# Kernel tuning notes

Hardware: AMD Instinct MI355X
Metric: run time of the kernel (lower is better)

## Reference

```python
"""Hybrid bidirectional encoder layer: parallel differential-attention and Fourier-mixing branches merged by per-channel sigmoid gates, followed by a squared-ReLU MLP.

Inputs:  x_prompt (BATCH, SEQ, D_MODEL), x_sample (DEC_BATCH, DEC_SEQ, D_MODEL), per-layer weights stacked on a leading DEPTH axis.
Outputs: (y_prompt (BATCH, SEQ, D_MODEL), y_sample (DEC_BATCH, DEC_SEQ, D_MODEL)).
"""
import math
import jax, jax.numpy as jnp
from jax import lax

D_MODEL = 1024
BATCH = 16
SEQ = 2048
DEPTH = 1
DEC_BATCH = 8
DEC_SEQ = 2048

N_HEADS = 8
HEAD_DIM = 64
V_HEAD_DIM = 2 * HEAD_DIM
QK_WIDTH = 2 * N_HEADS * HEAD_DIM
V_WIDTH = N_HEADS * V_HEAD_DIM
N_FOURIER_GROUPS = 4
FOURIER_GROUP = 128
FOURIER_WIDTH = N_FOURIER_GROUPS * FOURIER_GROUP
IN_WIDTH = 2 * QK_WIDTH + V_WIDTH + FOURIER_WIDTH
N_BRANCHES = 2
D_FF = 4 * D_MODEL
ROPE_THETA = 10000.0
Q_BLOCK = 128
EPS = 1e-6
LAMBDA_STD = 0.1


def rmsnorm(x, g):
    xf = x.astype(jnp.float32)
    y = xf * lax.rsqrt(jnp.mean(xf * xf, axis=-1, keepdims=True) + EPS)
    return (y * g.astype(jnp.float32)).astype(x.dtype)


def rope(x):
    S, Dh = x.shape[2], x.shape[3]
    half = Dh // 2
    freqs = ROPE_THETA ** (-jnp.arange(half, dtype=jnp.float32) * 2.0 / Dh)
    ang = jnp.arange(S, dtype=jnp.float32)[:, None] * freqs[None, :]
    cos, sin = jnp.cos(ang), jnp.sin(ang)
    xf = x.astype(jnp.float32)
    x1, x2 = xf[..., :half], xf[..., half:]
    out = jnp.concatenate([x1 * cos - x2 * sin, x2 * cos + x1 * sin], axis=-1)
    return out.astype(x.dtype)


def diff_attention(q, k, v, lam):
    B, H2, S, Dh = q.shape
    nb = S // Q_BLOCK
    qb = q.reshape(B, H2, nb, Q_BLOCK, Dh).transpose(2, 0, 1, 3, 4)
    scale = Dh ** -0.5

    def block(qblk):
        s = jnp.einsum('bhqd,bhkd->bhqk', qblk, k, preferred_element_type=jnp.float32) * scale
        p = jax.nn.softmax(s, axis=-1).reshape(B, N_HEADS, 2, Q_BLOCK, S)
        a = p[:, :, 0] - lam * p[:, :, 1]
        return jnp.einsum('bhqk,bhkd->bhqd', a.astype(v.dtype), v)

    o = lax.map(block, qb)
    return o.transpose(1, 2, 0, 3, 4).reshape(B, N_HEADS, S, V_HEAD_DIM)


def encoder_layer(x, lambda_init, g_mix, w_in, g_q, g_k, lam_q1, lam_k1, lam_q2, lam_k2,
                  g_sub, w_attn_br, w_four_br, w_gate, b_gate, w_out, g_mlp, w_up, w_down):
    B, S, _ = x.shape
    h = rmsnorm(x, g_mix)
    proj = h @ w_in
    q, k, v, f = jnp.split(proj, [QK_WIDTH, 2 * QK_WIDTH, 2 * QK_WIDTH + V_WIDTH], axis=-1)

    q = rmsnorm(q.reshape(B, S, 2 * N_HEADS, HEAD_DIM), g_q).transpose(0, 2, 1, 3)
    k = rmsnorm(k.reshape(B, S, 2 * N_HEADS, HEAD_DIM), g_k).transpose(0, 2, 1, 3)
    q, k = rope(q), rope(k)
    v = v.reshape(B, S, N_HEADS, V_HEAD_DIM).transpose(0, 2, 1, 3)
    lam = (jnp.exp(jnp.sum(lam_q1.astype(jnp.float32) * lam_k1.astype(jnp.float32)))
           - jnp.exp(jnp.sum(lam_q2.astype(jnp.float32) * lam_k2.astype(jnp.float32)))
           + lambda_init)
    o = diff_attention(q, k, v, lam)
    o = rmsnorm(o, g_sub) * (1.0 - lambda_init)
    o = o.transpose(0, 2, 1, 3).reshape(B, S, V_WIDTH)
    attn_out = o @ w_attn_br

    fg = f.reshape(B, S, N_FOURIER_GROUPS, FOURIER_GROUP).astype(jnp.float32)
    fr = jnp.real(jnp.fft.fft2(fg, axes=(1, 3), norm='ortho')).astype(x.dtype)
    four_out = fr.reshape(B, S, FOURIER_WIDTH) @ w_four_br

    gates = jax.nn.sigmoid((h @ w_gate + b_gate).astype(jnp.float32)).astype(x.dtype)
    gates = gates.reshape(B, S, N_BRANCHES, D_MODEL)
    mixed = gates[:, :, 0] * attn_out + gates[:, :, 1] * four_out
    x = x + mixed @ w_out

    h2 = rmsnorm(x, g_mlp)
    u = jnp.square(jax.nn.relu(h2 @ w_up))
    return x + u @ w_down


def setup_inputs(seed: int = 0) -> dict:
    key = jax.random.key(seed)
    ks = jax.random.split(key, 20)
    f32 = jnp.float32

    def nrm(k, shape, scale):
        return jax.random.normal(k, shape, f32) * scale

    def gain(k, shape):
        return 1.0 + 0.02 * jax.random.normal(k, shape, f32)

    L = DEPTH
    return {
        "x_prompt": jax.random.normal(ks[0], (BATCH, SEQ, D_MODEL), f32),
        "x_sample": jax.random.normal(ks[1], (DEC_BATCH, DEC_SEQ, D_MODEL), f32),
        "g_mix": gain(ks[2], (L, D_MODEL)),
        "w_in": nrm(ks[3], (L, D_MODEL, IN_WIDTH), D_MODEL ** -0.5),
        "g_q": gain(ks[4], (L, HEAD_DIM)),
        "g_k": gain(ks[5], (L, HEAD_DIM)),
        "lam_q1": nrm(ks[6], (L, HEAD_DIM), LAMBDA_STD),
        "lam_k1": nrm(ks[7], (L, HEAD_DIM), LAMBDA_STD),
        "lam_q2": nrm(ks[8], (L, HEAD_DIM), LAMBDA_STD),
        "lam_k2": nrm(ks[9], (L, HEAD_DIM), LAMBDA_STD),
        "g_sub": gain(ks[10], (L, V_HEAD_DIM)),
        "w_attn_br": nrm(ks[11], (L, V_WIDTH, D_MODEL), V_WIDTH ** -0.5),
        "w_four_br": nrm(ks[12], (L, FOURIER_WIDTH, D_MODEL), FOURIER_WIDTH ** -0.5),
        "w_gate": nrm(ks[13], (L, D_MODEL, N_BRANCHES * D_MODEL), D_MODEL ** -0.5),
        "b_gate": nrm(ks[14], (L, N_BRANCHES * D_MODEL), 0.02),
        "w_out": nrm(ks[15], (L, D_MODEL, D_MODEL), D_MODEL ** -0.5),
        "g_mlp": gain(ks[16], (L, D_MODEL)),
        "w_up": nrm(ks[17], (L, D_MODEL, D_FF), D_MODEL ** -0.5),
        "w_down": nrm(ks[18], (L, D_FF, D_MODEL), D_FF ** -0.5),
    }


def reference(x_prompt, x_sample, g_mix, w_in, g_q, g_k, lam_q1, lam_k1, lam_q2, lam_k2,
              g_sub, w_attn_br, w_four_br, w_gate, b_gate, w_out, g_mlp, w_up, w_down):
    yp, ys = x_prompt, x_sample
    for l in range(DEPTH):
        lambda_init = 0.8 - 0.6 * math.exp(-0.3 * l)
        params = (g_mix[l], w_in[l], g_q[l], g_k[l], lam_q1[l], lam_k1[l], lam_q2[l], lam_k2[l],
                  g_sub[l], w_attn_br[l], w_four_br[l], w_gate[l], b_gate[l], w_out[l],
                  g_mlp[l], w_up[l], w_down[l])
        yp = encoder_layer(yp, lambda_init, *params)
        ys = encoder_layer(ys, lambda_init, *params)
    return (yp, ys)
```

## Files before the change

kernel.hip:

```cpp
#include <hip/hip_runtime.h>
#include <hip/hip_cooperative_groups.h>
#include <hip/hip_bf16.h>
#include <cstdio>
#include <cstdint>
namespace cg = cooperative_groups;

#ifndef MK_N_LAUNCHES
#define MK_N_LAUNCHES 1
#endif

#ifndef REP_P0
#define REP_P0 1
#endif
#ifndef REP_P1A
#define REP_P1A 1
#endif
#ifndef REP_P1B
#define REP_P1B 1
#endif
#ifndef REP_DFT
#define REP_DFT 1
#endif
#ifndef REP_P3
#define REP_P3 1
#endif
#ifndef REP_P5
#define REP_P5 1
#endif
#define LAS __attribute__((address_space(3)))
#define GAS __attribute__((address_space(1)))
typedef unsigned short bf16_t;
typedef short bf16x8 __attribute__((ext_vector_type(8)));
typedef float f32x4 __attribute__((ext_vector_type(4)));
typedef float f32x2 __attribute__((ext_vector_type(2)));
typedef float f32x16 __attribute__((ext_vector_type(16)));
typedef unsigned u32x4 __attribute__((ext_vector_type(4)));
typedef unsigned u32x2 __attribute__((ext_vector_type(2)));
typedef short s16x4 __attribute__((ext_vector_type(4)));
typedef __bf16 bf16x2_t __attribute__((ext_vector_type(2)));

constexpr int DM = 1024, SEQ = 2048, NBATCH = 24, NB_PROMPT = 16, M = NBATCH * SEQ;
constexpr int NH = 8, HD = 64, FF = 4096, FW = 512;
constexpr int N1 = 5120;
constexpr float EPS = 1e-6f;
constexpr float LAMBDA_INIT = 0.2f;
constexpr float C2 = 0.125f * 1.4426950408889634f;

constexpr size_t MiB = 1u << 20;
constexpr size_t WS_CTL = 0;
constexpr size_t WS_SSQ = 1 * MiB;
constexpr size_t WS_WUP = 2 * MiB, WS_WDN = 10 * MiB;
constexpr size_t WS_XB = 18 * MiB;
constexpr size_t WS_QO = 114 * MiB;
constexpr size_t WS_K = 210 * MiB;
constexpr size_t WS_V = 306 * MiB;
constexpr size_t WS_FT = 402 * MiB;
constexpr size_t WS_W1 = 450 * MiB;
constexpr size_t WS_DFT = 461 * MiB;
constexpr size_t WS_WMIX = 477 * MiB;
constexpr size_t WS_WOUT = 481 * MiB;
constexpr size_t WS_ROPE = 483 * MiB;
constexpr size_t WS_U = 114 * MiB;
constexpr size_t WS_WMIX2 = 498 * MiB;
constexpr size_t WS_END = 502 * MiB;

constexpr int RING_BYTES = 131072;
constexpr int LDS_BYTES = 147456;

namespace pg8 {
constexpr int BM = 256, BK = 64, HALF = 128, HTB = HALF * BK * 2, NXCD = 8, WGM = 8;
__host__ __device__ __forceinline__ int lds_byte(int r, int c) { const int st = (r >> 4) * 2 + (c >> 5), rr = r & 15, cc = c & 31, ob = rr * 64 + cc * 2; return st * 1024 + (ob ^ (((ob >> 9) & 1) << 5)); }
__host__ __device__ __forceinline__ void stage_rc(int b, int& R, int& C) { const int st = b / 1024, sb = b % 1024, swz = sb ^ (((sb >> 9) & 1) << 5); R = (st >> 1) * 16 + swz / 64; C = (st & 1) * 32 + (swz % 64) / 2; }
__host__ __device__ __forceinline__ int perm32(int rho) { const int n = rho >> 4, i = rho & 15; return 8 * (i >> 2) + 4 * n + (i & 3); }

struct Unit { int pm, pn, pb; };
struct Gemm { const bf16_t* A; const bf16_t* Bt; int lda, ldb, K; size_t bsA, bsB; const bf16_t* A2; int ksplit; int hB, tB, adiv; const bf16_t* Bt2 = nullptr; };

struct StaticOrder {
    int nM, nN, nwg, G, c;
    __device__ void init(int nM_, int nN_, int nB_, int G_, int c_) { nM = nM_; nN = nN_; nwg = nM_ * nN_ * nB_; G = G_; c = c_; }
    __device__ bool next(int i, Unit& u) const {
        const long L = (long)i * G + c; if (L >= nwg) return false;
        int wgid = (int)L; { const int q = nwg / NXCD, r = nwg % NXCD, xcd = wgid % NXCD, off = wgid / NXCD; wgid = (xcd < r ? xcd * (q + 1) : r * (q + 1) + (xcd - r) * q) + off; }
        const int per = nM * nN; u.pb = wgid / per; const int id = wgid % per;
        const int nig = WGM * nN, gid = id / nig, fm = gid * WGM, gsz = (nM - fm) < WGM ? (nM - fm) : WGM;
        u.pm = fm + ((id % nig) % gsz); u.pn = (id % nig) / gsz; return true;
    }
};

__device__ __forceinline__ unsigned cvt_pk_bf16(float lo, float hi) { f32x2 v = {lo, hi}; bf16x2_t b = __builtin_convertvector(v, bf16x2_t); return __builtin_bit_cast(unsigned, b); }
__device__ __forceinline__ u32x4 pack8(const f32x4 a, const f32x4 b) { u32x4 w; w.x = cvt_pk_bf16(a[0], a[1]); w.y = cvt_pk_bf16(a[2], a[3]); w.z = cvt_pk_bf16(b[0], b[1]); w.w = cvt_pk_bf16(b[2], b[3]); return w; }
__device__ __forceinline__ void unpack8(const u32x4 w, f32x4& a, f32x4& b) {
    a[0] = __uint_as_float(w.x << 16); a[1] = __uint_as_float(w.x & 0xffff0000u); a[2] = __uint_as_float(w.y << 16); a[3] = __uint_as_float(w.y & 0xffff0000u);
    b[0] = __uint_as_float(w.z << 16); b[1] = __uint_as_float(w.z & 0xffff0000u); b[2] = __uint_as_float(w.w << 16); b[3] = __uint_as_float(w.w & 0xffff0000u); }

__device__ __forceinline__ float quad_sum(float v) {
    auto a = __builtin_amdgcn_permlane16_swap(__float_as_uint(v), __float_as_uint(v), false, false); v = __uint_as_float(a[0]) + __uint_as_float(a[1]);
    auto b = __builtin_amdgcn_permlane32_swap(__float_as_uint(v), __float_as_uint(v), false, false); return __uint_as_float(b[0]) + __uint_as_float(b[1]); }
typedef f32x4 Acc[2][2][4][2];

template <class Epi, bool ALIGN_EPI, bool SPLITA>
__device__ __forceinline__ void gemm_phase(LAS unsigned char* lds, const Gemm g, const StaticOrder& S, const Epi& E) {
    int tid = threadIdx.x; asm volatile("" : "+v"(tid));
    const int wid = __builtin_amdgcn_readfirstlane(tid >> 6), lane = tid & 63, wr = wid >> 2, wc = wid & 3, fr = lane & 15, fq = lane >> 4;
    const int K = g.K, nt = K / BK;
    unsigned voffA[2], voffB[2];
#pragma unroll
    for (int i = 0; i < 2; ++i) { int R, C; stage_rc(tid * 16 + i * 8192, R, C); const int Rb = (R & ~31) + perm32(R & 31);
        voffA[i] = (unsigned)(R * g.lda + C) * 2u; voffB[i] = (unsigned)(Rb * g.ldb + C) * 2u; }
    const size_t kstep = (size_t)(BK * 2);
    const size_t hstepA = (size_t)HALF * g.lda * 2, hstepB = (size_t)g.hB * g.ldb * 2;
    const size_t tstepA = 2 * hstepA, tstepB = (size_t)g.tB * g.ldb * 2;
    [[maybe_unused]] unsigned voffAm[2] = {0u, 0u};
    if constexpr (SPLITA) {
#pragma unroll
        for (int i = 0; i < 2; ++i) { int R, C; stage_rc(tid * 16 + i * 8192, R, C); voffAm[i] = (unsigned)((HALF - 1 - R) * g.lda + C) * 2u; }
    }
    auto kofs = [&](int t) -> size_t { if constexpr (Epi::KBLK) return (size_t)(t >> 2) * (BM * BM * 2) + (size_t)(t & 3) * kstep; else return (size_t)t * kstep; };
    auto mirrored = [&](const Unit& u) -> bool { return SPLITA && (u.pm & 4) != 0; };
    auto baseA1 = [&](const Unit& u) -> const char* {
        if (SPLITA && (u.pm & 4)) return (const char*)g.A + ((size_t)(u.pm & ~7) * BM + (size_t)(2048 - BM * (u.pm & 7) - (HALF - 1))) * g.lda * 2;
        if constexpr (Epi::KBLK) return (const char*)g.A + (size_t)u.pm * ((size_t)BM * g.K * 2);
        return (const char*)g.A + (size_t)u.pm * tstepA + (size_t)(u.pb / g.adiv) * g.bsA * 2; };
    auto kofsB = [&](int t) -> size_t { if constexpr (Epi::KBLKB) return (size_t)(t >> 2) * (BM * BM * 2) + (size_t)(t & 3) * kstep; else return (size_t)t * kstep; };
    auto baseB = [&](const Unit& u) -> const char* {
        if constexpr (Epi::KBLKB) return (const char*)g.Bt + (size_t)u.pn * ((size_t)BM * g.K * 2);
        return (const char*)((SPLITA && (u.pm & 4)) ? g.Bt2 : g.Bt) + (size_t)u.pn * tstepB + (size_t)u.pb * g.bsB * 2; };
    const unsigned ldsw = (unsigned)wid * 1024u;
    const int aoff = lds_byte(wr * 64 + fr, fq * 8), boff = lds_byte(wc * 32 + fr, fq * 8);
#define PG8_SA(b, h) (((b) * 2 + (h)) * HTB)
#define PG8_SB(b, h) ((4 + (b) * 2 + (h)) * HTB)
#define PG8_STAGE(bufoff, gbase, voff) do { _Pragma("unroll") for (int _i = 0; _i < 2; ++_i) \
        __builtin_amdgcn_global_load_lds((const unsigned*)((const char*)(gbase) + (voff)[_i]), (LAS unsigned*)(lds + (bufoff) + ldsw + _i * 8192), 16, 0, 0); } while (0)
#define PG8_LDA(dst, b, h) do { _Pragma("unroll") for (int m = 0; m < 4; ++m) _Pragma("unroll") for (int k = 0; k < 2; ++k) dst[m][k] = *(const LAS bf16x8*)(lds + PG8_SA(b, h) + aoff + m * 2048 + k * 1024); } while (0)
#define PG8_LDB(dst, b, h) do { _Pragma("unroll") for (int n = 0; n < 2; ++n) _Pragma("unroll") for (int k = 0; k < 2; ++k) dst[n][k] = *(const LAS bf16x8*)(lds + PG8_SB(b, h) + boff + n * 2048 + k * 1024); } while (0)
#define PG8_MMA(ai, bj, At, Bt) do { __builtin_amdgcn_s_setprio(1); _Pragma("unroll") for (int m = 0; m < 4; ++m) _Pragma("unroll") for (int n = 0; n < 2; ++n) _Pragma("unroll") for (int k = 0; k < 2; ++k) \
        acc[ai][bj][m][n] = __builtin_amdgcn_mfma_f32_16x16x32_bf16(Bt[n][k], At[m][k], acc[ai][bj][m][n], 0, 0, 0); __builtin_amdgcn_s_setprio(0); } while (0)
#define PG8_WAIT_V(n) asm volatile("s_waitcnt vmcnt(" #n ")" ::: "memory")
#define PG8_WAIT_L(n) asm volatile("s_waitcnt lgkmcnt(" #n ")" ::: "memory")
#define PG8_BAR __builtin_amdgcn_s_barrier()
#define PG8_SCHED __builtin_amdgcn_sched_barrier(0)
    Unit cur, nxt; int ui = 0;
    if (!S.next(0, cur)) return;
    Acc acc;
#pragma unroll
    for (int a = 0; a < 2; ++a)
#pragma unroll
        for (int b = 0; b < 2; ++b)
#pragma unroll
            for (int m = 0; m < 4; ++m)
#pragma unroll
                for (int n = 0; n < 2; ++n) acc[a][b][m][n] = (f32x4){0.f, 0.f, 0.f, 0.f};
    bf16x8 At[4][2], B0[2][2], B1[2][2];
    const char* cA = baseA1(cur); const char* cB = baseB(cur);
    const char* cA2 = SPLITA ? (const char*)g.A2 + (size_t)cur.pm * tstepA : cA;
    bool mirC = mirrored(cur);
    { const unsigned vo[2] = {mirC ? voffAm[0] : voffA[0], mirC ? voffAm[1] : voffA[1]}; const char* cAh = mirC ? cA - hstepA : cA + hstepA;
      PG8_STAGE(PG8_SB(0, 0), cB, voffB); PG8_STAGE(PG8_SB(0, 1), cB + hstepB, voffB); PG8_STAGE(PG8_SA(0, 0), cA, vo); PG8_STAGE(PG8_SA(0, 1), cAh, vo);
      if (wr == 1) PG8_BAR;
      PG8_WAIT_V(2); PG8_BAR;
      PG8_STAGE(PG8_SB(1, 0), cB + kstep, voffB); PG8_STAGE(PG8_SA(1, 0), cA + kofs(1), vo); PG8_STAGE(PG8_SB(1, 1), cB + hstepB + kstep, voffB); }
    PG8_WAIT_V(6); PG8_BAR;
    for (;;) {
        const bool has_next = S.next(ui + 1, nxt);
        const char* nA = has_next ? baseA1(nxt) : cA;
        const char* nB = has_next ? baseB(nxt) : cB;
        const bool mirN = has_next ? mirrored(nxt) : mirC;
        for (int t = 0; t < nt; t += 2) {
            const bool last = (t == nt - 2);
            if constexpr (Epi::MIDK) { if (t == g.ksplit) E.mid(acc, cur, wr, wc, fr, fq); }
            const char *a1, *a2;
            if constexpr (SPLITA) {
                a1 = (t + 1 < g.ksplit) ? cA + (size_t)(t + 1) * kstep : cA2 + (size_t)(t + 1 - g.ksplit) * kstep;
                a2 = last ? nA : ((t + 2 < g.ksplit) ? cA + (size_t)(t + 2) * kstep : cA2 + (size_t)(t + 2 - g.ksplit) * kstep);
            } else { a1 = cA + kofs(t + 1); a2 = last ? nA : cA + kofs(t + 2); }
            const char* b2 = last ? nB : cB + kofsB(t + 2);
            const char* a3 = a2 + kstep; const char* b3 = b2 + kstep;
            const bool m1 = SPLITA && mirC && (t + 1 < g.ksplit), m2 = SPLITA && (last ? mirN : (mirC && (t + 2 < g.ksplit)));
            const unsigned vo1[2] = {m1 ? voffAm[0] : voffA[0], m1 ? voffAm[1] : voffA[1]}, vo2[2] = {m2 ? voffAm[0] : voffA[0], m2 ? voffAm[1] : voffA[1]};
            const char* a1h = m1 ? a1 - hstepA : a1 + hstepA; const char* a2h = m2 ? a2 - hstepA : a2 + hstepA;
            PG8_LDB(B0, 0, 0); PG8_LDB(B1, 0, 1); PG8_SCHED; PG8_LDA(At, 0, 0); PG8_STAGE(PG8_SA(1, 1), a1h, vo1);
            PG8_WAIT_V(8); PG8_WAIT_L(0); PG8_BAR; PG8_MMA(0, 0, At, B0); PG8_MMA(0, 1, At, B1); PG8_BAR; PG8_SCHED;
            PG8_LDA(At, 0, 1); PG8_STAGE(PG8_SB(0, 0), b2, voffB); PG8_STAGE(PG8_SB(0, 1), b2 + hstepB, voffB); PG8_STAGE(PG8_SA(0, 0), a2, vo2);
            PG8_WAIT_V(8); PG8_WAIT_L(0); PG8_BAR; PG8_MMA(1, 0, At, B0); PG8_MMA(1, 1, At, B1); PG8_BAR; PG8_SCHED;
            PG8_LDB(B0, 1, 0); PG8_LDB(B1, 1, 1); PG8_SCHED; PG8_LDA(At, 1, 0); PG8_STAGE(PG8_SA(0, 1), a2h, vo2);
            PG8_WAIT_V(8); PG8_WAIT_L(0); PG8_BAR; PG8_MMA(0, 0, At, B0); PG8_MMA(0, 1, At, B1); PG8_BAR; PG8_SCHED;
            PG8_LDA(At, 1, 1); PG8_STAGE(PG8_SB(1, 0), b3, voffB); PG8_STAGE(PG8_SB(1, 1), b3 + hstepB, voffB); PG8_STAGE(PG8_SA(1, 0), a3, vo2);
            PG8_WAIT_V(8); PG8_WAIT_L(0); PG8_BAR; PG8_MMA(1, 0, At, B0); PG8_MMA(1, 1, At, B1); PG8_BAR; PG8_SCHED;
        }
        if constexpr (ALIGN_EPI) { if (wr == 0) PG8_BAR; }
        E(acc, cur, wr, wc, fr, fq);
        if (!has_next) break;
#pragma unroll
        for (int a = 0; a < 2; ++a)
#pragma unroll
            for (int b = 0; b < 2; ++b)
#pragma unroll
                for (int m = 0; m < 4; ++m)
#pragma unroll
                    for (int n = 0; n < 2; ++n) acc[a][b][m][n] = (f32x4){0.f, 0.f, 0.f, 0.f};
        cur = nxt; cA = nA; cB = nB; mirC = mirN; if constexpr (SPLITA) cA2 = (const char*)g.A2 + (size_t)cur.pm * tstepA; ++ui;
        if constexpr (ALIGN_EPI) { if (wr == 1) PG8_BAR; }
    }
    PG8_WAIT_V(0);
    if constexpr (!ALIGN_EPI) { if (wr == 0) PG8_BAR; }
    PG8_BAR;
#undef PG8_SA
#undef PG8_SB
#undef PG8_STAGE
#undef PG8_LDA
#undef PG8_LDB
#undef PG8_MMA
#undef PG8_WAIT_V
#undef PG8_WAIT_L
#undef PG8_BAR
#undef PG8_SCHED
}

struct EpiFT {
    static constexpr bool KBLKB = false; static constexpr bool KBLK = false; static constexpr bool MIDK = false;
    bf16_t* O;
    __device__ __forceinline__ void mid(Acc&, const Unit&, int, int, int, int) const {}
    __device__ __forceinline__ void operator()(const Acc& acc, const Unit& u, int wr, int wc, int fr, int fq) const {
        const int row0 = u.pm * BM + wr * 64 + fr, col0 = u.pb * 1024 + u.pn * 128 + wc * 32 + 8 * fq;
#pragma unroll
        for (int ai = 0; ai < 2; ++ai)
#pragma unroll
            for (int m = 0; m < 4; ++m) { bf16_t* rowp = O + (size_t)(row0 + ai * HALF + m * 16) * M + col0;
                *(u32x4*)(rowp) = pack8(acc[ai][0][m][0] + acc[ai][1][m][0], acc[ai][0][m][1] + acc[ai][1][m][1]);
                *(u32x4*)(rowp + NBATCH * 1024) = pack8(acc[ai][0][m][0] - acc[ai][1][m][0], acc[ai][0][m][1] - acc[ai][1][m][1]); }
    }
};
struct EpiDft {
    static constexpr bool KBLKB = false; static constexpr bool KBLK = false; static constexpr bool MIDK = false;
    bf16_t* O;
    __device__ __forceinline__ void mid(Acc&, const Unit&, int, int, int, int) const {}
    __device__ __forceinline__ void operator()(const Acc& acc, const Unit& u, int wr, int wc, int fr, int fq) const {
        const int parity = u.pb / NBATCH, batch = u.pb - parity * NBATCH;
        const int r0 = u.pm * BM + wr * 64 + fr, col0 = u.pn * BM + wc * 32 + 8 * fq;
        bf16_t* base0 = O + (size_t)batch * SEQ * DM + col0;
#pragma unroll
        for (int ai = 0; ai < 2; ++ai)
#pragma unroll
            for (int m = 0; m < 4; ++m) { const int r = r0 + ai * HALF + m * 16, pq = r >> 9, k = 2 * (r & 511) + parity;
                bf16_t* base = base0 + pq * 512;
#pragma unroll
                for (int bj = 0; bj < 2; ++bj) { const u32x4 w = pack8(acc[ai][bj][m][0], acc[ai][bj][m][1]);
                    if (k != 0) { *(u32x4*)(base + (size_t)k * DM + bj * HALF) = w; }
                    else if (pq == 0) { *(u32x4*)(base + bj * HALF) = w; }
                    else { *(u32x4*)(base - 512 + (size_t)1024 * DM + bj * HALF) = w;
                           const u32x4 z = {0u, 0u, 0u, 0u}; *(u32x4*)(base + bj * HALF) = z; *(u32x4*)(base + (size_t)1024 * DM + bj * HALF) = z; } } }
    }
};
struct EpiG1 {
    static constexpr bool KBLKB = false; static constexpr bool KBLK = false; static constexpr bool MIDK = false;
    bf16_t *QO, *KB, *VB, *G0; const float *ropec, *ropes; const LAS float* cst;
    __device__ __forceinline__ void mid(Acc&, const Unit&, int, int, int, int) const {}
    __device__ __forceinline__ void operator()(const Acc& acc, const Unit& u, int wr, int wc, int fr, int fq) const {
        const int row0 = u.pm * BM + wr * 64 + fr; const int pn = u.pn;
        if (pn < 8) {
            const bool isq = pn < 4; const int hm = 4 * (pn & 3) + wc; bf16_t* dst = (isq ? QO : KB) + hm * 64 + 8 * fq; const LAS float* g = cst + 2048 + (isq ? 0 : 64) + 8 * fq;
            const float sc = isq ? C2 : 1.0f;
            const f32x4 gl0 = *(const LAS f32x4*)(g), gl1 = *(const LAS f32x4*)(g + 4), gh0 = *(const LAS f32x4*)(g + 32), gh1 = *(const LAS f32x4*)(g + 36);
            const f32x4 k0 = *(const LAS f32x4*)(cst + 2176 + 8 * fq), k1 = *(const LAS f32x4*)(cst + 2176 + 8 * fq + 4);
            const f32x4 t0 = *(const LAS f32x4*)(cst + 2208 + 8 * fq), t1 = *(const LAS f32x4*)(cst + 2208 + 8 * fq + 4);
#pragma unroll
            for (int ai = 0; ai < 2; ++ai) {
                const int sb = (row0 + ai * HALF) & (SEQ - 1);
                f32x4 c0 = *(const f32x4*)(ropec + sb * 32 + 8 * fq), c1 = *(const f32x4*)(ropec + sb * 32 + 8 * fq + 4);
                f32x4 s0 = *(const f32x4*)(ropes + sb * 32 + 8 * fq), s1 = *(const f32x4*)(ropes + sb * 32 + 8 * fq + 4);
#pragma unroll
                for (int m = 0; m < 4; ++m) {
                    const int row = row0 + ai * HALF + m * 16;
                    if (m > 0) { const f32x4 nc0 = c0 * k0 - s0 * t0, ns0 = s0 * k0 + c0 * t0, nc1 = c1 * k1 - s1 * t1, ns1 = s1 * k1 + c1 * t1; c0 = nc0; s0 = ns0; c1 = nc1; s1 = ns1; }
                    const f32x4 a0 = acc[ai][0][m][0], a1 = acc[ai][0][m][1], b0 = acc[ai][1][m][0], b1 = acc[ai][1][m][1];
                    f32x4 q2 = a0 * a0 + a1 * a1 + b0 * b0 + b1 * b1; float ss = (q2[0] + q2[1]) + (q2[2] + q2[3]);
                    ss = quad_sum(ss);
                    const float rinv = __builtin_amdgcn_rsqf(ss * (1.0f / 64.0f) + EPS) * sc;
                    const f32x4 y00 = a0 * rinv * gl0, y01 = a1 * rinv * gl1, y10 = b0 * rinv * gh0, y11 = b1 * rinv * gh1;
                    const f32x4 o00 = y00 * c0 - y10 * s0, o01 = y01 * c1 - y11 * s1, o10 = y10 * c0 + y00 * s0, o11 = y11 * c1 + y01 * s1;
                    bf16_t* rowp = dst + (size_t)row * DM;
                    *(u32x4*)(rowp) = pack8(o00, o01); *(u32x4*)(rowp + 32) = pack8(o10, o11);
                }
                asm volatile("" ::: "memory");
            }
        } else if (pn < 12) {
            const int col0 = (pn - 8) * BM + wc * 32 + 8 * fq;
#pragma unroll
            for (int ai = 0; ai < 2; ++ai)
#pragma unroll
                for (int m = 0; m < 4; ++m) { bf16_t* rowp = VB + (size_t)(row0 + ai * HALF + m * 16) * DM + col0;
#pragma unroll
                    for (int bj = 0; bj < 2; ++bj) *(u32x4*)(rowp + bj * HALF) = pack8(acc[ai][bj][m][0], acc[ai][bj][m][1]); }
        } else {
            const int col0 = (pn - 12) * 128 + wc * 32 + 8 * fq;
            const f32x4 ba0 = *(const LAS f32x4*)(cst + col0), ba1 = *(const LAS f32x4*)(cst + col0 + 4), bb0 = *(const LAS f32x4*)(cst + 1024 + col0), bb1 = *(const LAS f32x4*)(cst + 1024 + col0 + 4);
            const float NL2E = -1.4426950408889634f;
#pragma unroll
            for (int ai = 0; ai < 2; ++ai)
#pragma unroll
                for (int m = 0; m < 4; ++m) {
                    const int grow = row0 + ai * HALF + m * 16;
                    const size_t off = (size_t)(grow >> 8) * (BM * DM) + (size_t)(col0 >> 7) * (BM * 128) + (size_t)(grow & (BM - 1)) * 128 + (col0 & 127);
                    f32x4 z0[2] = {acc[ai][0][m][0] + ba0, acc[ai][0][m][1] + ba1}, z1[2] = {acc[ai][1][m][0] + bb0, acc[ai][1][m][1] + bb1};
                    u32x4 w = {0u, 0u, 0u, 0u}; const float C255 = 1.0f / 255.0f;
#pragma unroll
                    for (int n = 0; n < 2; ++n)
#pragma unroll
                        for (int e = 0; e < 4; ++e) {
                            const float e0 = __builtin_amdgcn_exp2f(fminf(z0[n][e] * NL2E, 40.f)), e1 = __builtin_amdgcn_exp2f(fminf(z1[n][e] * NL2E, 40.f));
                            const float q0 = fmaxf(__builtin_amdgcn_rcpf(__builtin_fmaf(e0, C255, C255)) + 0.5f, 1.0f), q1 = __builtin_amdgcn_rcpf(__builtin_fmaf(e1, C255, C255)) + 0.5f;
                            w[n] = __builtin_amdgcn_cvt_pk_u8_f32(q0, (unsigned)e, w[n]); w[2 + n] = __builtin_amdgcn_cvt_pk_u8_f32(q1, (unsigned)e, w[2 + n]); }
                    *(u32x4*)(G0 + off) = w;
                }
        }
    }
};
struct EpiMix {
    static constexpr bool KBLKB = false; static constexpr bool KBLK = false; static constexpr bool MIDK = true;
    const bf16_t* G0; bf16_t* O;
    template <int MODE> __device__ __forceinline__ void scale(Acc& acc, const Unit& u, int wr, int wc, int fr, int fq) const {
        int row0 = u.pm * BM + wr * 64 + fr; const int col0 = u.pn * BM + wc * 32 + 8 * fq;
        asm volatile("" : "+v"(row0));
        u32x4 gv[2][4][2];
#pragma unroll
        for (int ai = 0; ai < 2; ++ai)
#pragma unroll
            for (int m = 0; m < 4; ++m)
#pragma unroll
                for (int bj = 0; bj < 2; ++bj) { const int grow = row0 + ai * HALF + m * 16, gcol = col0 + bj * HALF;
                    const bf16_t* gp = G0 + (size_t)(grow >> 8) * (BM * DM) + (size_t)(gcol >> 7) * (BM * 128) + (size_t)(grow & (BM - 1)) * 128 + (gcol & 127);
                    if (MODE == 0) gv[ai][m][bj] = *(const u32x4*)gp;
                    else { const u32x2 h = *(const u32x2*)gp; gv[ai][m][bj] = (u32x4){h.x, h.y, 0u, 0u}; } }
        asm volatile("" ::: "memory");
#pragma unroll
        for (int ai = 0; ai < 2; ++ai)
#pragma unroll
            for (int m = 0; m < 4; ++m)
#pragma unroll
                for (int bj = 0; bj < 2; ++bj)
#pragma unroll
                    for (int n = 0; n < 2; ++n)
#pragma unroll
                        for (int e = 0; e < 4; ++e) { const float q0 = (float)((gv[ai][m][bj][n] >> (8 * e)) & 255u);
                            if (MODE == 0) { const float q1 = (float)((gv[ai][m][bj][2 + n] >> (8 * e)) & 255u); acc[ai][bj][m][n][e] *= q1 * __builtin_amdgcn_rcpf(q0); }
                            else acc[ai][bj][m][n][e] *= q0 * (1.0f / 255.0f); }
        asm volatile("" ::: "memory");
    }
    __device__ __forceinline__ void mid(Acc& acc, const Unit& u, int wr, int wc, int fr, int fq) const { scale<0>(acc, u, wr, wc, fr, fq); }
    __device__ __forceinline__ void operator()(Acc& acc, const Unit& u, int wr, int wc, int fr, int fq) const {
        scale<1>(acc, u, wr, wc, fr, fq);
        const int row0 = u.pm * BM + wr * 64 + fr, col0 = u.pn * BM + wc * 32 + 8 * fq;
#pragma unroll
        for (int ai = 0; ai < 2; ++ai)
#pragma unroll
            for (int m = 0; m < 4; ++m) { bf16_t* rowp = O + (size_t)u.pm * (BM * DM) + (size_t)u.pn * (BM * BM) + (size_t)((row0 + ai * HALF + m * 16) & (BM - 1)) * BM + (col0 & (BM - 1));
#pragma unroll
                for (int bj = 0; bj < 2; ++bj) *(u32x4*)(rowp + bj * HALF) = pack8(acc[ai][bj][m][0], acc[ai][bj][m][1]); }
    }
};
struct EpiOut {
    static constexpr bool KBLKB = false; static constexpr bool KBLK = true;  static constexpr bool MIDK = false;
    const float* xn; bf16_t* X1B; float* ssq;
    __device__ __forceinline__ void mid(Acc&, const Unit&, int, int, int, int) const {}
    __device__ __forceinline__ void operator()(const Acc& acc, const Unit& u, int wr, int wc, int fr, int fq) const {
        const int row0 = u.pm * BM + wr * 64 + fr, col0 = u.pn * BM + wc * 32 + 8 * fq;
#pragma unroll
        for (int ai = 0; ai < 2; ++ai) {
            u32x4 xw[4][2]; float nr[4];
#pragma unroll
            for (int m = 0; m < 4; ++m) { nr[m] = xn[row0 + ai * HALF + m * 16];
#pragma unroll
                for (int bj = 0; bj < 2; ++bj) xw[m][bj] = *(const u32x4*)(X1B + (size_t)(row0 + ai * HALF + m * 16) * DM + col0 + bj * HALF); }
#pragma unroll
            for (int m = 0; m < 4; ++m) {
                const int row = row0 + ai * HALF + m * 16; const size_t off = (size_t)row * DM + col0; float ss = 0.f;
#pragma unroll
                for (int bj = 0; bj < 2; ++bj) {
                    f32x4 xa, xb2; unpack8(xw[m][bj], xa, xb2);
                    const f32x4 v0 = xa * nr[m] + acc[ai][bj][m][0], v1 = xb2 * nr[m] + acc[ai][bj][m][1];
                    *(u32x4*)(X1B + off + bj * HALF) = pack8(v0, v1);
                    const f32x4 q = v0 * v0 + v1 * v1; ss += (q[0] + q[1]) + (q[2] + q[3]); }
                ss = quad_sum(ss);
                if (fq == 0) atomicAdd(ssq + row, ss);
            }
            asm volatile("" ::: "memory");
        }
    }
};
struct EpiUp {
    static constexpr bool KBLKB = false; static constexpr bool KBLK = false; static constexpr bool MIDK = false;
    const float* ssq; bf16_t* U;
    __device__ __forceinline__ void mid(Acc&, const Unit&, int, int, int, int) const {}
    __device__ __forceinline__ void operator()(const Acc& acc, const Unit& u, int wr, int wc, int fr, int fq) const {
        const int row0 = u.pm * BM + wr * 64 + fr, col0 = u.pn * BM + wc * 32 + 8 * fq;
#pragma unroll
        for (int ai = 0; ai < 2; ++ai)
#pragma unroll
            for (int m = 0; m < 4; ++m) {
                const int row = row0 + ai * HALF + m * 16; const float rinv = __builtin_amdgcn_rsqf(ssq[row] * (1.0f / DM) + EPS);
                bf16_t* rowp = U + (size_t)u.pm * (BM * FF) + (size_t)u.pn * (BM * BM) + (size_t)(row & (BM - 1)) * BM + (col0 & (BM - 1));
#pragma unroll
                for (int bj = 0; bj < 2; ++bj) { f32x4 v0 = acc[ai][bj][m][0] * rinv, v1 = acc[ai][bj][m][1] * rinv;
#pragma unroll
                    for (int e = 0; e < 4; ++e) { const float a = fmaxf(v0[e], 0.f), b = fmaxf(v1[e], 0.f); v0[e] = a * a; v1[e] = b * b; }
                    *(u32x4*)(rowp + bj * HALF) = pack8(v0, v1); }
            }
    }
};
struct EpiDown {
    static constexpr bool KBLKB = true; static constexpr bool KBLK = true; static constexpr bool MIDK = false;
    float* out; const bf16_t* X1B;
    __device__ __forceinline__ void mid(Acc&, const Unit&, int, int, int, int) const {}
    __device__ __forceinline__ void operator()(const Acc& acc, const Unit& u, int wr, int wc, int fr, int fq) const {
        const int row0 = u.pm * BM + wr * 64 + fr, col0 = u.pn * BM + wc * 32 + 8 * fq;
#pragma unroll
        for (int ai = 0; ai < 2; ++ai) {
            u32x4 xv[4][2];
#pragma unroll
            for (int m = 0; m < 4; ++m)
#pragma unroll
                for (int bj = 0; bj < 2; ++bj) xv[m][bj] = *(const u32x4*)(X1B + (size_t)(row0 + ai * HALF + m * 16) * DM + col0 + bj * HALF);
#pragma unroll
            for (int m = 0; m < 4; ++m)
#pragma unroll
                for (int bj = 0; bj < 2; ++bj) { float* rowp = out + (size_t)(row0 + ai * HALF + m * 16) * DM + col0 + bj * HALF; f32x4 a, b; unpack8(xv[m][bj], a, b);
                    *(f32x4*)(rowp) = a + acc[ai][bj][m][0]; *(f32x4*)(rowp + 4) = b + acc[ai][bj][m][1]; }
            asm volatile("" ::: "memory");
        }
    }
};
}

namespace att {
constexpr int KVBLK = 64, NT = SEQ / KVBLK, QB = 256;
constexpr int KSLOT = 8192, VSLOT = 16384, NSLOT = 3;
constexpr int LDS_K = 0, LDS_V = NSLOT * KSLOT, LDS_ST = LDS_V + NSLOT * VSLOT, LDS_WS = LDS_ST + 8 * 8192, LDS_END = LDS_WS + 8 * 256;
static_assert(LDS_END <= RING_BYTES + 12288, "attention LDS");
typedef LAS const char* lds_cptr;
typedef short v4i16_t __attribute__((ext_vector_type(4)));
__device__ __forceinline__ int crow(int r, int hi) { return (r & 3) + 8 * (r >> 2) + 4 * hi; }
__device__ __forceinline__ void glds16(const void* gsrc, unsigned lds_dst) { unsigned keep;
    asm volatile("s_mov_b32 %0, m0\n\ts_mov_b32 m0, %2\n\ts_nop 0\n\tglobal_load_lds_dwordx4 %1, off\n\ts_mov_b32 m0, %0" : "=&s"(keep) : "v"(gsrc), "s"(lds_dst) : "memory"); }
__device__ __forceinline__ s16x4 vtr(lds_cptr p) { return __builtin_bit_cast(s16x4, __builtin_amdgcn_ds_read_tr16_b64_v4i16((LAS v4i16_t*)p)); }
__device__ __forceinline__ void kload2(bf16x8* kf, lds_cptr kp, int j) { kf[2 * j] = *(const LAS bf16x8*)(kp + j * 2048); kf[2 * j + 1] = *(const LAS bf16x8*)(kp + j * 2048 + 512); }
#define ATT_WAIT_BAR(N) asm volatile("s_waitcnt vmcnt(" #N ") lgkmcnt(0)\n\ts_barrier" ::: "memory")
#define ATT_SB() __builtin_amdgcn_sched_barrier(0)
#define ATT_PIN(x) asm volatile("" : "+v"(x))
#define ATT_MFMA(a, b, c) __builtin_amdgcn_mfma_f32_32x32x16_bf16(a, b, c, 0, 0, 0)
#define ATT_PK(lo, hi) pg8::cvt_pk_bf16(lo, hi)

__device__ __forceinline__ void attn_unit(int b, int h, int qb, bool first, bool has_next, int nb, int nh, bf16_t* QO, const bf16_t* __restrict__ K, const bf16_t* __restrict__ V, float lam, char* shm) {
    int tid = threadIdx.x; asm volatile("" : "+v"(tid));
    const int lane = tid & 63, r32 = lane & 31, hi = lane >> 5; const int wid = __builtin_amdgcn_readfirstlane(tid >> 6);
    const long rowbase = (long)b * SEQ; const int q0 = qb * QB;
    const unsigned lds0 = (unsigned)(uintptr_t)shm;
    const long klane = (long)lane * DM + wid * 8;
    const long vlane = (long)(16 * (wid & 3) + (lane >> 2)) * DM + (wid >> 2) * 32 + (lane & 3) * 8;
    const bf16_t* vsrc0 = V + rowbase * DM + h * 128 + vlane;
    const unsigned vdst = lds0 + LDS_V + wid * 1024, kdst = lds0 + LDS_K + wid * 1024;
    const lds_cptr shm3 = (lds_cptr)shm;
    const lds_cptr vp0 = shm3 + LDS_V + ((lane >> 4) & 1) * 32 + (lane & 3) * 8 + (4 * hi + ((lane & 15) >> 2)) * 64;
    const lds_cptr kp0 = shm3 + LDS_K + hi * 1024 + r32 * 16;
    f32x16 o[4];
#pragma unroll 1
    for (int map = 0; map < 2; ++map) {
        const int hm = 2 * h + map;
        const bf16_t* ksrc = K + rowbase * DM + hm * 64 + klane;
        const bf16_t* Qw = QO + (rowbase + q0 + wid * 32) * DM + hm * 64;
        bf16x8 qr[4];
#pragma unroll
        for (int d0 = 0; d0 < 4; ++d0) qr[d0] = *reinterpret_cast<const bf16x8*>(&Qw[(long)r32 * DM + d0 * 16 + hi * 8]);
#define DMA_K(t, slot) glds16(ksrc + (long)(t) * KVBLK * DM, (unsigned)__builtin_amdgcn_readfirstlane(kdst + (slot) * KSLOT))
#define DMA_V(t, slot) do { glds16(vsrc0 + (long)(t) * KVBLK * DM, (unsigned)__builtin_amdgcn_readfirstlane(vdst + (slot) * VSLOT)); \
        glds16(vsrc0 + (long)(t) * KVBLK * DM + 64, (unsigned)__builtin_amdgcn_readfirstlane(vdst + (slot) * VSLOT + 8192)); } while (0)
        if (map == 0 && first) { DMA_K(0, 0); DMA_V(0, 0); DMA_K(1, 1); DMA_K(2, 2); }
        float l_reg = 0.f;
#pragma unroll
        for (int d0 = 0; d0 < 4; ++d0) o[d0] = f32x16{};
        f32x16 pA0, pA1, pB0, pB1; bf16x8 kf[8]; s16x4 vlo[4], vhi[4]; u32x4 pw0, pw1, pw2, pw3;
        int sl_prev = 0, sl_cur = 0, sl_next = 1;
#define ROT() do { sl_prev = sl_cur; sl_cur = sl_next; sl_next = (sl_next == 2) ? 0 : sl_next + 1; } while (0)
        ATT_WAIT_BAR(4);
        { const lds_cptr kp = kp0; pA0 = f32x16{}; pA1 = f32x16{};
#pragma unroll
          for (int d0 = 0; d0 < 4; ++d0) { const bf16x8 k0 = *(const LAS bf16x8*)(kp + d0 * 2048), k1 = *(const LAS bf16x8*)(kp + d0 * 2048 + 512);
              pA0 = ATT_MFMA(k0, qr[d0], pA0); pA1 = ATT_MFMA(k1, qr[d0], pA1); }
#pragma unroll
          for (int r = 0; r < 16; ++r) { pA0[r] = __builtin_amdgcn_exp2f(pA0[r]); pA1[r] = __builtin_amdgcn_exp2f(pA1[r]); }
          ATT_PIN(pA0); ATT_PIN(pA1); }
        ATT_SB();
        ATT_WAIT_BAR(0);
        DMA_K(3, 0); DMA_V(1, 1);
        ROT();
#pragma unroll
        for (int j = 0; j < 4; ++j) kload2(kf, kp0 + sl_cur * KSLOT, j);
        ATT_WAIT_BAR(3);
#define VOFF(j) ((((j) & 3) * 4096) + (((j) >> 2) * 1024))
#define VRD(j) do { vlo[(j) & 3] = vtr(vp_ + VOFF(j)); vhi[(j) & 3] = vtr(vp_ + VOFF(j) + 512); } while (0)
#define VFR(j) (bf16x8){vlo[(j) & 3][0], vlo[(j) & 3][1], vlo[(j) & 3][2], vlo[(j) & 3][3], vhi[(j) & 3][0], vhi[(j) & 3][1], vhi[(j) & 3][2], vhi[(j) & 3][3]}
#define PAF(k) __builtin_bit_cast(bf16x8, pw##k)
#define EX(v) __builtin_amdgcn_exp2f(v)
#define GAPA(MF, A0, A1, A2, A3, W0, W1, PW) do { MF; sacc += A0; sacc += A1; sacc += A2; sacc += A3; ATT_PIN(sacc); W0; W1; ATT_PIN(PW); ATT_SB(); } while (0)
#define GAPB(MF, X, B, RD) do { MF; X[B] = EX(X[B]); X[B + 1] = EX(X[B + 1]); ATT_PIN(X); RD; ATT_SB(); } while (0)
#define KRD(G, j) do { if (G) { kload2(kf, kp0 + sl_next * KSLOT, j); } } while (0)
#define NOP_ do { } while (0)
#define STEP(C0, C1, P0, P1, t, GK, GV, GL) do { ATT_SB(); \
        const lds_cptr vp_ = vp0 + sl_prev * VSLOT; \
        VRD(0); ATT_SB(); float sacc = (P0[0] + P0[1]); \
        GAPA(C0 = ATT_MFMA(kf[0], qr[0], (f32x16{})), P0[2], P0[3], P0[4], P0[5],     pw0[0] = ATT_PK(P0[0], P0[1]),   pw0[1] = ATT_PK(P0[2], P0[3]),   pw0); \
        VRD(1); ATT_SB(); GAPA(C1 = ATT_MFMA(kf[1], qr[0], (f32x16{})), P0[6], P0[7], P0[8], P0[9],     pw0[2] = ATT_PK(P0[4], P0[5]),   pw0[3] = ATT_PK(P0[6], P0[7]),   pw0); \
        VRD(2); ATT_SB(); GAPA(C0 = ATT_MFMA(kf[2], qr[1], C0),          P0[10], P0[11], P0[12], P0[13], pw1[0] = ATT_PK(P0[8], P0[9]),   pw1[1] = ATT_PK(P0[10], P0[11]), pw1); \
        VRD(3); ATT_SB(); GAPA(C1 = ATT_MFMA(kf[3], qr[1], C1),          P0[14], P0[15], P1[0], P1[1],   pw1[2] = ATT_PK(P0[12], P0[13]), pw1[3] = ATT_PK(P0[14], P0[15]), pw1); \
        GAPA(C0 = ATT_MFMA(kf[4], qr[2], C0),          P1[2], P1[3], P1[4], P1[5],     pw2[0] = ATT_PK(P1[0], P1[1]),   pw2[1] = ATT_PK(P1[2], P1[3]),   pw2); \
        GAPA(C1 = ATT_MFMA(kf[5], qr[2], C1),          P1[6], P1[7], P1[8], P1[9],     pw2[2] = ATT_PK(P1[4], P1[5]),   pw2[3] = ATT_PK(P1[6], P1[7]),   pw2); \
        GAPA(C0 = ATT_MFMA(kf[6], qr[3], C0),          P1[10], P1[11], P1[12], P1[13], pw3[0] = ATT_PK(P1[8], P1[9]),   pw3[1] = ATT_PK(P1[10], P1[11]), pw3); \
        GAPA(C1 = ATT_MFMA(kf[7], qr[3], C1),          P1[14], P1[15], 0.f, 0.f,       pw3[2] = ATT_PK(P1[12], P1[13]), pw3[3] = ATT_PK(P1[14], P1[15]), pw3); \
        l_reg += sacc; \
        if (GK) { DMA_K((t) + 3, sl_cur); } if (GV) { DMA_V((t) + 1, sl_next); } \
        ATT_SB(); \
        GAPB(o[0] = ATT_MFMA(PAF(0), VFR(0), o[0]),   C0, 0,  VRD(4)); \
        GAPB(o[1] = ATT_MFMA(PAF(0), VFR(1), o[1]),   C0, 2,  VRD(5)); \
        GAPB(o[2] = ATT_MFMA(PAF(0), VFR(2), o[2]),   C0, 4,  VRD(6)); \
        GAPB(o[3] = ATT_MFMA(PAF(0), VFR(3), o[3]),   C0, 6,  VRD(7)); \
        GAPB(o[0] = ATT_MFMA(PAF(1), VFR(4), o[0]),   C0, 8,  VRD(8)); \
        GAPB(o[1] = ATT_MFMA(PAF(1), VFR(5), o[1]),   C0, 10, VRD(9)); \
        KRD(GL, 0); GAPB(o[2] = ATT_MFMA(PAF(1), VFR(6), o[2]),   C0, 12, VRD(10)); \
        GAPB(o[3] = ATT_MFMA(PAF(1), VFR(7), o[3]),   C0, 14, VRD(11)); \
        KRD(GL, 1); GAPB(o[0] = ATT_MFMA(PAF(2), VFR(8), o[0]),   C1, 0,  VRD(12)); \
        GAPB(o[1] = ATT_MFMA(PAF(2), VFR(9), o[1]),   C1, 2,  VRD(13)); \
        KRD(GL, 2); GAPB(o[2] = ATT_MFMA(PAF(2), VFR(10), o[2]),  C1, 4,  VRD(14)); \
        GAPB(o[3] = ATT_MFMA(PAF(2), VFR(11), o[3]),  C1, 6,  VRD(15)); \
        KRD(GL, 3); GAPB(o[0] = ATT_MFMA(PAF(3), VFR(12), o[0]),  C1, 8,  NOP_); \
        GAPB(o[1] = ATT_MFMA(PAF(3), VFR(13), o[1]),  C1, 10, NOP_); \
        GAPB(o[2] = ATT_MFMA(PAF(3), VFR(14), o[2]),  C1, 12, NOP_); \
        GAPB(o[3] = ATT_MFMA(PAF(3), VFR(15), o[3]),  C1, 14, NOP_); \
        } while (0)
        int t = 1;
#pragma unroll 1
        for (; t + 1 <= NT - 4; t += 2) {
            STEP(pB0, pB1, pA0, pA1, t, true, true, true);     ATT_WAIT_BAR(3); ROT();
            STEP(pA0, pA1, pB0, pB1, t + 1, true, true, true); ATT_WAIT_BAR(3); ROT();
        }
        STEP(pB0, pB1, pA0, pA1, NT - 3, false, true, true);   ATT_WAIT_BAR(2); ROT();
        STEP(pA0, pA1, pB0, pB1, NT - 2, false, true, true);   ATT_WAIT_BAR(0); ROT();
        STEP(pB0, pB1, pA0, pA1, NT - 1, false, false, false);
        { float sacc = pB0[0] + pB0[1];
#pragma unroll
          for (int r = 2; r < 16; ++r) sacc += pB0[r];
#pragma unroll
          for (int r = 0; r < 16; ++r) sacc += pB1[r];
          l_reg += sacc;
          pw0 = (u32x4){ATT_PK(pB0[0], pB0[1]), ATT_PK(pB0[2], pB0[3]), ATT_PK(pB0[4], pB0[5]), ATT_PK(pB0[6], pB0[7])};
          pw1 = (u32x4){ATT_PK(pB0[8], pB0[9]), ATT_PK(pB0[10], pB0[11]), ATT_PK(pB0[12], pB0[13]), ATT_PK(pB0[14], pB0[15])};
          pw2 = (u32x4){ATT_PK(pB1[0], pB1[1]), ATT_PK(pB1[2], pB1[3]), ATT_PK(pB1[4], pB1[5]), ATT_PK(pB1[6], pB1[7])};
          pw3 = (u32x4){ATT_PK(pB1[8], pB1[9]), ATT_PK(pB1[10], pB1[11]), ATT_PK(pB1[12], pB1[13]), ATT_PK(pB1[14], pB1[15])};
          ATT_SB();
          const lds_cptr vp = vp0 + sl_cur * VSLOT;
#pragma unroll
          for (int d0 = 0; d0 < 4; ++d0) {
              const s16x4 l0 = vtr(vp + d0 * 4096), h0 = vtr(vp + d0 * 4096 + 512), l1 = vtr(vp + d0 * 4096 + 1024), h1 = vtr(vp + d0 * 4096 + 1536);
              const s16x4 l2 = vtr(vp + d0 * 4096 + 2048), h2 = vtr(vp + d0 * 4096 + 2560), l3 = vtr(vp + d0 * 4096 + 3072), h3 = vtr(vp + d0 * 4096 + 3584);
              o[d0] = ATT_MFMA(PAF(0), ((bf16x8){l0[0], l0[1], l0[2], l0[3], h0[0], h0[1], h0[2], h0[3]}), o[d0]);
              o[d0] = ATT_MFMA(PAF(1), ((bf16x8){l1[0], l1[1], l1[2], l1[3], h1[0], h1[1], h1[2], h1[3]}), o[d0]);
              o[d0] = ATT_MFMA(PAF(2), ((bf16x8){l2[0], l2[1], l2[2], l2[3], h2[0], h2[1], h2[2], h2[3]}), o[d0]);
              o[d0] = ATT_MFMA(PAF(3), ((bf16x8){l3[0], l3[1], l3[2], l3[3], h3[0], h3[1], h3[2], h3[3]}), o[d0]); } }
#undef STEP
#undef GAPA
#undef GAPB
#undef KRD
#undef NOP_
#undef VRD
#undef VFR
#undef VOFF
#undef PAF
#undef EX
#undef ROT
#undef DMA_K
#undef DMA_V
        ATT_SB();
        asm volatile("s_waitcnt lgkmcnt(0)\n\ts_barrier" ::: "memory");
        ATT_SB();
        if (map == 0 || has_next) {
            const bf16_t* nk = (map == 0) ? ksrc + 64 : K + (long)nb * SEQ * DM + (2 * nh) * 64 + klane;
            const bf16_t* nv = (map == 0) ? vsrc0 : V + (long)nb * SEQ * DM + nh * 128 + vlane;
            glds16(nk, (unsigned)__builtin_amdgcn_readfirstlane(kdst)); glds16(nv, (unsigned)__builtin_amdgcn_readfirstlane(vdst)); glds16(nv + 64, (unsigned)__builtin_amdgcn_readfirstlane(vdst + 8192));
            glds16(nk + (long)KVBLK * DM, (unsigned)__builtin_amdgcn_readfirstlane(kdst + KSLOT)); glds16(nk + 2L * KVBLK * DM, (unsigned)__builtin_amdgcn_readfirstlane(kdst + 2 * KSLOT)); }
        ATT_SB();
        { auto rr = __builtin_amdgcn_permlane32_swap(__float_as_uint(l_reg), __float_as_uint(l_reg), false, false); l_reg = __uint_as_float(rr[0]) + __uint_as_float(rr[1]); }
        int elane = lane; asm volatile("" : "+v"(elane));
        const int er32 = elane & 31, ehi = elane >> 5;
        float* wsf = (float*)(shm + LDS_WS) + wid * 64;
        u32x4* stash = (u32x4*)(shm + LDS_ST + wid * 8192);
        if (ehi == 0) wsf[er32] = l_reg;
        asm volatile("s_waitcnt lgkmcnt(0)" ::: "memory");
        float rli[16];
#pragma unroll
        for (int r = 0; r < 16; ++r) rli[r] = __builtin_amdgcn_rcpf(wsf[crow(r, ehi)]);
        asm volatile("s_waitcnt lgkmcnt(0)" ::: "memory");
        if (map == 0) {
#pragma unroll
            for (int d0 = 0; d0 < 4; ++d0)
#pragma unroll
                for (int i = 0; i < 2; ++i) { u32x4 w;
#pragma unroll
                    for (int j = 0; j < 4; ++j) { const int r = 8 * i + 2 * j; w[j] = pg8::cvt_pk_bf16(o[d0][r] * rli[r], o[d0][r + 1] * rli[r + 1]); }
                    stash[(d0 * 2 + i) * 64 + elane] = w; }
        } else {
            float ssr[16];
#pragma unroll
            for (int r = 0; r < 16; ++r) ssr[r] = 0.f;
#pragma unroll
            for (int d0 = 0; d0 < 4; ++d0)
#pragma unroll
                for (int i = 0; i < 2; ++i) { const u32x4 w = stash[(d0 * 2 + i) * 64 + elane];
#pragma unroll
                    for (int j = 0; j < 4; ++j) { const int r = 8 * i + 2 * j;
                        const float a = __uint_as_float(w[j] << 16) - lam * (o[d0][r] * rli[r]), c = __uint_as_float(w[j] & 0xffff0000u) - lam * (o[d0][r + 1] * rli[r + 1]);
                        o[d0][r] = a; o[d0][r + 1] = c; ssr[r] += a * a; ssr[r + 1] += c * c; } }
#pragma unroll
            for (int r = 0; r < 16; ++r) {
#pragma unroll
                for (int off = 1; off < 32; off <<= 1) ssr[r] += __shfl_xor(ssr[r], off);
                ssr[r] = __builtin_amdgcn_rsqf(ssr[r] * (1.0f / 128.0f) + EPS); }
            asm volatile("s_waitcnt lgkmcnt(0)" ::: "memory");
            bf16_t* stg = (bf16_t*)stash;
#pragma unroll
            for (int d0 = 0; d0 < 4; ++d0)
#pragma unroll
                for (int r = 0; r < 16; ++r) { const unsigned pk = pg8::cvt_pk_bf16(o[d0][r] * ssr[r], 0.f); stg[crow(r, ehi) * 128 + d0 * 32 + er32] = (bf16_t)(pk & 0xffffu); }
            asm volatile("s_waitcnt lgkmcnt(0)" ::: "memory");
            bf16_t* Ow = QO + (rowbase + q0 + wid * 32) * DM + h * 128;
#pragma unroll
            for (int i = 0; i < 8; ++i) { const int row = i * 4 + (elane >> 4), ch = elane & 15; const u32x4 v = *(const u32x4*)(stg + row * 128 + ch * 8); *(u32x4*)(Ow + (long)row * DM + ch * 8) = v; }
            asm volatile("s_waitcnt lgkmcnt(0)" ::: "memory");
        }
    }
}
#undef ATT_WAIT_BAR
#undef ATT_SB
#undef ATT_PIN
#undef ATT_MFMA
#undef ATT_PK
}

__device__ __forceinline__ float wave_sum(float v) {
#pragma unroll
    for (int o = 1; o < 64; o <<= 1) v += __shfl_xor(v, o);
    return v;
}
__device__ __forceinline__ void p0_transpose_item(const float* src, int ldn, int scol0, int k0, const float* ks, int kmask, float cs, bf16_t* dst, int drow0, int dld, int dk0, LAS float* scr, int lane) {
    f32x4 v[8]; float sc[8];
#pragma unroll
    for (int i = 0; i < 8; ++i) { const int kk = 8 * i + (lane >> 3); v[i] = *(const f32x4*)(src + (size_t)(k0 + kk) * ldn + scol0 + (lane & 7) * 4); sc[i] = ks ? ks[(k0 + kk) & kmask] * cs : cs; }
#pragma unroll
    for (int i = 0; i < 8; ++i) { const int kk = 8 * i + (lane >> 3); LAS float* d = scr + kk * 33 + (lane & 7) * 4; d[0] = v[i][0] * sc[i]; d[1] = v[i][1] * sc[i]; d[2] = v[i][2] * sc[i]; d[3] = v[i][3] * sc[i]; }
    asm volatile("s_waitcnt lgkmcnt(0)" ::: "memory");
    const int c = lane & 7;
#pragma unroll
    for (int j = 0; j < 4; ++j) { const int n = (lane >> 3) + 8 * j; const LAS float* s = scr + (8 * c) * 33 + n;
        u32x4 o; o.x = pg8::cvt_pk_bf16(s[0 * 33], s[1 * 33]); o.y = pg8::cvt_pk_bf16(s[2 * 33], s[3 * 33]); o.z = pg8::cvt_pk_bf16(s[4 * 33], s[5 * 33]); o.w = pg8::cvt_pk_bf16(s[6 * 33], s[7 * 33]);
        *(u32x4*)(dst + (size_t)(drow0 + n) * dld + dk0 + k0 + 8 * c) = o; }
    asm volatile("s_waitcnt lgkmcnt(0)" ::: "memory");
}
__device__ const double ROPE_F[32] = {
    0.15915494309189535, 0.11934937021124886, 0.08949940160889101, 0.06711508300522726, 0.050329212104487035, 0.03774158471741977, 0.0283021958306234, 0.02122365276477766,
    0.015915494309189534, 0.011934937021124886, 0.008949940160889102, 0.006711508300522725, 0.005032921210448704, 0.003774158471741977, 0.00283021958306234, 0.0021223652764777662,
    0.0015915494309189536, 0.0011934937021124885, 0.0008949940160889102, 0.0006711508300522726, 0.0005032921210448703, 0.00037741584717419774, 0.00028302195830623395, 0.0002122365276477766,
    0.00015915494309189535, 0.00011934937021124886, 8.949940160889102e-05, 6.711508300522725e-05, 5.0329212104487035e-05, 3.774158471741978e-05, 2.8302195830623396e-05, 2.122365276477766e-05};

#define XB_TMO      128
#define XB_XCNT(j)  (256  + 64 * (j))
#define XB_XSUB(j)  (1280 + 64 * (j))
#define XB_XGEN(j)  (2304 + 64 * (j))
#define XB_TOP      3328
#define XB_TOPGEN   3392
#define XCD_BAR_WORDS 3456
#define XB_SPIN_CAP (1u << 18)
__device__ __forceinline__ unsigned xb_ld(unsigned* p)              { return __hip_atomic_load(p, __ATOMIC_RELAXED, __HIP_MEMORY_SCOPE_AGENT); }
__device__ __forceinline__ unsigned xb_add(unsigned* p, unsigned v) { return __hip_atomic_fetch_add(p, v, __ATOMIC_RELAXED, __HIP_MEMORY_SCOPE_AGENT); }
__device__ __forceinline__ unsigned xb_xcc_id() { return (unsigned)__builtin_amdgcn_s_getreg((3 << 11) | 20) & 0xFu; }
#define XB_SPIN(cond, bar) do { unsigned _sp = 0; while (cond) { __builtin_amdgcn_s_sleep(1); \
    if ((++_sp & 255u) == 0u) { if (xb_ld(&(bar)[XB_TMO])) break; if (_sp > XB_SPIN_CAP) { atomicAdd(&(bar)[XB_TMO], 1u); break; } } } } while (0)
struct XcdBarrier { unsigned* bar; unsigned x; volatile LAS unsigned* st; };
__device__ __forceinline__ XcdBarrier xcd_barrier_post(unsigned* bar, volatile LAS unsigned* st) {
    XcdBarrier b; b.bar = bar; b.x = xb_xcc_id(); b.st = st;
    if (threadIdx.x == 0) (void)xb_add(&bar[XB_XCNT(b.x)], 1u);
    return b;
}
__device__ __forceinline__ void xcd_barrier_complete(unsigned* bar, unsigned x, unsigned& nloc, unsigned& nx) {
    const unsigned G = gridDim.x * gridDim.y * gridDim.z;
    unsigned sum, cnt, mine, sp = 0u;
    for (;;) {
        sum = 0u; cnt = 0u; mine = 0u;
#pragma unroll
        for (unsigned j = 0; j < 16; ++j) { const unsigned c = xb_ld(&bar[XB_XCNT(j)]); sum += c; cnt += (c > 0u) ? 1u : 0u; mine = (j == x) ? c : mine; }
        if (sum == G) break;
        __builtin_amdgcn_s_sleep(1);
        if ((++sp & 255u) == 0u) { if (xb_ld(&bar[XB_TMO])) break; if (sp > XB_SPIN_CAP) { atomicAdd(&bar[XB_TMO], 1u); break; } }
    }
    nloc = mine > 0u ? mine : 1u; nx = cnt > 0u ? cnt : 1u;
}
__device__ __forceinline__ void xcd_barrier(const XcdBarrier& b) {
    asm volatile("s_waitcnt vmcnt(0)" ::: "memory");
    __syncthreads();
    if (threadIdx.x == 0) {
        unsigned* bar = b.bar;
        __builtin_amdgcn_s_waitcnt(0);
        unsigned nloc = b.st[0], nx = b.st[1];
        if (nloc == 0u) { xcd_barrier_complete(bar, b.x, nloc, nx); b.st[0] = nloc; b.st[1] = nx; }
        const unsigned old = xb_add(&bar[XB_XSUB(b.x)], 1u);
        const unsigned gen = old / nloc;
        if (old + 1u == (gen + 1u) * nloc) {
            __builtin_amdgcn_fence(__ATOMIC_RELEASE, "agent");
            asm volatile("s_waitcnt vmcnt(0)" ::: "memory");
            const unsigned og = xb_add(&bar[XB_TOP], 1u);
            const unsigned tg = og / nx;
            if (og + 1u == (tg + 1u) * nx) xb_add(&bar[XB_TOPGEN], 1u);
            else XB_SPIN(xb_ld(&bar[XB_TOPGEN]) == tg, bar);
            __builtin_amdgcn_fence(__ATOMIC_ACQUIRE, "agent");
            xb_add(&bar[XB_XGEN(b.x)], 1u);
            asm volatile("s_waitcnt vmcnt(0)" ::: "memory");
        } else {
            XB_SPIN(xb_ld(&bar[XB_XGEN(b.x)]) == gen, bar);
            __builtin_amdgcn_fence(__ATOMIC_ACQUIRE, "agent");
            asm volatile("s_waitcnt vmcnt(0)" ::: "memory");
        }
    }
    __syncthreads();
}

__device__ __forceinline__ void xcd_split_arrive(unsigned* w, const XcdBarrier& b) {
    asm volatile("s_waitcnt vmcnt(0)" ::: "memory");
    __syncthreads();
    if (threadIdx.x == 0) {
        const unsigned nloc = b.st[0], nx = b.st[1];
        const unsigned old = xb_add(&w[XB_XSUB(b.x)], 1u);
        if (old + 1u == nloc) {
            __builtin_amdgcn_fence(__ATOMIC_RELEASE, "agent");
            asm volatile("s_waitcnt vmcnt(0)" ::: "memory");
            const unsigned og = xb_add(&w[XB_TOP], 1u);
            if (og + 1u == nx) xb_add(&w[XB_TOPGEN], 1u);
        }
    }
}
__device__ __forceinline__ void xcd_split_wait(unsigned* w, const XcdBarrier& b) {
    if (threadIdx.x == 0) {
        XB_SPIN(xb_ld(&w[XB_TOPGEN]) == 0u, b.bar);
        __builtin_amdgcn_fence(__ATOMIC_ACQUIRE, "agent");
        asm volatile("s_waitcnt vmcnt(0)" ::: "memory");
    }
    __syncthreads();
}

struct Args { const float* in[19]; float* out; unsigned char* ws; int ph_lo, ph_hi; };

__global__ void __launch_bounds__(512, 2) fwd_kernel(Args args) {
    extern __shared__ __attribute__((aligned(16))) unsigned char lds_raw[];
    LAS unsigned char* lds = (LAS unsigned char*)lds_raw;
    const int tid = threadIdx.x, lane = tid & 63, wave = __builtin_amdgcn_readfirstlane(tid >> 6);
    const int G = gridDim.x, bx = blockIdx.x;
    const int vcu = (G % 8 == 0) ? (bx % 8) * (G / 8) + bx / 8 : bx;
    unsigned char* ws = args.ws;
    const float* x_p = args.in[0]; const float* x_s = args.in[1]; const float* g_mix = args.in[2]; const float* w_in = args.in[3]; const float* g_q = args.in[4]; const float* g_k = args.in[5];
    const float* lam_q1 = args.in[6]; const float* lam_k1 = args.in[7]; const float* lam_q2 = args.in[8]; const float* lam_k2 = args.in[9]; const float* g_sub = args.in[10];
    const float* w_attn = args.in[11]; const float* w_four = args.in[12]; const float* w_gate = args.in[13]; const float* b_gate = args.in[14]; const float* w_out = args.in[15];
    const float* g_mlp = args.in[16]; const float* w_up = args.in[17]; const float* w_down = args.in[18];
    float* out = args.out;
    float* SSQ = (float*)(ws + WS_SSQ);
    bf16_t* WUP = (bf16_t*)(ws + WS_WUP); bf16_t* WDN = (bf16_t*)(ws + WS_WDN); bf16_t* XB = (bf16_t*)(ws + WS_XB); bf16_t* QO = (bf16_t*)(ws + WS_QO);
    bf16_t* KB = (bf16_t*)(ws + WS_K); bf16_t* VB = (bf16_t*)(ws + WS_V); bf16_t* FT = (bf16_t*)(ws + WS_FT); bf16_t* W1 = (bf16_t*)(ws + WS_W1); bf16_t* DFT = (bf16_t*)(ws + WS_DFT);
    bf16_t* WMIX = (bf16_t*)(ws + WS_WMIX); bf16_t* WMIX2 = (bf16_t*)(ws + WS_WMIX2); bf16_t* WOUT = (bf16_t*)(ws + WS_WOUT); float* ROPEC = (float*)(ws + WS_ROPE); float* ROPES = ROPEC + SEQ * 32; bf16_t* UB = (bf16_t*)(ws + WS_U);
    bf16_t* G0 = (bf16_t*)out;
    bf16_t* MIXED = KB; bf16_t* PQ = (bf16_t*)out + (size_t)M * DM; bf16_t* X1B = XB;
    float* XN = (float*)(ws + WS_SSQ + 256 * 1024);

    const int lo = args.ph_lo, hi = args.ph_hi;
#define IN(k) (lo <= (k) && (k) < hi)
    unsigned* BARW = (unsigned*)(ws + WS_CTL);
    volatile LAS unsigned* MISC = (volatile LAS unsigned*)(lds + LDS_BYTES - 64);
    if (tid < 16) MISC[tid] = 0u;
    __syncthreads();
    XcdBarrier xbar = xcd_barrier_post(BARW, MISC);
#if MK_N_LAUNCHES == 1
#define SEAM(k) do { if (IN(k) && IN((k) + 1)) xcd_barrier(xbar); } while (0)
#else
#define SEAM(k) do { } while (0)
#endif

    if (IN(0)) for (int rep_ = 0; rep_ < REP_P0; ++rep_) {
        LAS float* scr = (LAS float*)(lds + wave * 16384);
        LAS float* tab = (LAS float*)(lds + 8 * 16384);
        if (tid < 128) { tab[tid] = cospif((float)tid * (1.0f / 64.0f)); tab[128 + tid] = sinpif((float)tid * (1.0f / 64.0f)); }
        __syncthreads();
        const bool wrole = wave >= 4;
        const int gw = vcu * 4 + (wave & 3), NGW = G * 4;
        if (wrole) {
        constexpr int IA = 1024, IB = 512, IC = 1024, ID = 256, NEARLY = IA + IB + IC + ID;
        for (int it = gw; it < NEARLY; it += NGW) {
            int r = it;
            if (r < IA) { const int rb = r >> 4, kb = r & 15, pn = rb >> 3, bj = (rb >> 2) & 1, wc = rb & 3, base = (pn < 4) ? 0 : 1024;
                p0_transpose_item(w_in, 3584, base + 64 * (4 * (pn & 3) + wc) + 32 * bj, 64 * kb, g_mix, 1023, 1.f, W1, 32 * rb, DM, 0, scr, lane); continue; } r -= IA;
            if (r < IB) { const int rb = r >> 4, kb = r & 15; p0_transpose_item(w_in, 3584, 2048 + 32 * rb, 64 * kb, g_mix, 1023, 1.f, W1, 2048 + 32 * rb, DM, 0, scr, lane); continue; } r -= IB;
            if (r < IC) { const int rb = r >> 4, kb = r & 15, pl = rb >> 3, bj = (rb >> 2) & 1, wc = rb & 3;
                p0_transpose_item(w_gate, 2048, bj * 1024 + 128 * pl + 32 * wc, 64 * kb, g_mix, 1023, 1.f, W1, 3072 + 32 * rb, DM, 0, scr, lane); continue; } r -= IC;
            { const int rb = r >> 4, kb = r & 15; p0_transpose_item(w_in, 3584, 3072 + 32 * rb, 64 * kb, g_mix, 1023, 1.f, W1, 5120 + 32 * rb, DM, 0, scr, lane); }
        }
        const int gt = vcu * 256 + (tid & 255), NGT = G * 256;
        for (int it = gt; it < 2048 * 128; it += NGT) { const int r2 = it >> 7, s0 = (it & 127) * 8, parity = r2 >> 10, r = r2 & 1023; const bool special = (parity == 0 && r == 512);
            const int kk = special ? 1024 : 2 * (r & 511) + parity; const bool usecos = (r < 512) || special; float v[8];
#pragma unroll
            for (int e = 0; e < 8; ++e) { const float ang = (float)((kk * (s0 + e)) & 2047) * (1.0f / 1024.0f); v[e] = usecos ? cospif(ang) : sinpif(ang); }
            u32x4 o; o.x = pg8::cvt_pk_bf16(v[0], v[1]); o.y = pg8::cvt_pk_bf16(v[2], v[3]); o.z = pg8::cvt_pk_bf16(v[4], v[5]); o.w = pg8::cvt_pk_bf16(v[6], v[7]);
            *(u32x4*)(DFT + (size_t)r2 * 1024 + s0) = o; }
        for (int it = gt; it < SEQ * 32; it += NGT) { const int s = it >> 5, d = it & 31; double t = (double)s * ROPE_F[d]; t -= __builtin_floor(t); const float a = (float)(2.0 * t);
            ROPEC[it] = cospif(a); ROPES[it] = sinpif(a); }
        for (int it = gt; it < M; it += NGT) SSQ[it] = 0.f;
        } else
        {
            auto xrowp = [&](int m) -> const f32x4* { return (const f32x4*)((m < NB_PROMPT * SEQ) ? x_p + (size_t)m * DM : x_s + (size_t)(m - NB_PROMPT * SEQ) * DM) + lane; };
            f32x4 v[4], w[4], nv[4], nw[4];
            { const f32x4* a = xrowp(gw); const f32x4* b = xrowp(gw + NGW);
#pragma unroll
              for (int j = 0; j < 4; ++j) { nv[j] = a[64 * j]; nw[j] = b[64 * j]; } }
            for (int m = gw; m < M; m += 2 * NGW) {
                const int m2 = m + NGW, mn = m + 2 * NGW;
#pragma unroll
                for (int j = 0; j < 4; ++j) { v[j] = nv[j]; w[j] = nw[j]; }
                if (mn < M) { const f32x4* a = xrowp(mn); const f32x4* b = xrowp(mn + NGW);
#pragma unroll
                    for (int j = 0; j < 4; ++j) { nv[j] = a[64 * j]; nw[j] = b[64 * j]; } }
                float s0 = 0.f, s1 = 0.f;
#pragma unroll
                for (int j = 0; j < 4; ++j) { s0 += (v[j].x * v[j].x + v[j].y * v[j].y) + (v[j].z * v[j].z + v[j].w * v[j].w); s1 += (w[j].x * w[j].x + w[j].y * w[j].y) + (w[j].z * w[j].z + w[j].w * w[j].w); }
                const float n0 = sqrtf(wave_sum(s0) * (1.0f / DM) + EPS), n1 = sqrtf(wave_sum(s1) * (1.0f / DM) + EPS), r0 = 1.0f / n0, r1 = 1.0f / n1;
                if (lane == 0) { XN[m] = n0; XN[m2] = n1; }
                u32x2* o0 = (u32x2*)(XB + (size_t)m * DM) + lane; u32x2* o1 = (u32x2*)(XB + (size_t)m2 * DM) + lane;
#pragma unroll
                for (int j = 0; j < 4; ++j) { u32x2 a, b; a.x = pg8::cvt_pk_bf16(v[j].x * r0, v[j].y * r0); a.y = pg8::cvt_pk_bf16(v[j].z * r0, v[j].w * r0);
                    b.x = pg8::cvt_pk_bf16(w[j].x * r1, w[j].y * r1); b.y = pg8::cvt_pk_bf16(w[j].z * r1, w[j].w * r1); o0[64 * j] = a; o1[64 * j] = b; }
            }
        }
        __syncthreads();
    }
    SEAM(0);

    if (IN(1)) {
        for (int rep_ = 0; rep_ < REP_P1A; ++rep_)
        { pg8::Gemm g{XB, W1, DM, DM, DM, 0, 0, nullptr, 0, 128, 256, 1}; pg8::StaticOrder S; S.init(M / 256, N1 / 256, 1, G, bx);
          LAS float* cst = (LAS float*)(lds + RING_BYTES);
          for (int i = tid; i < 2240; i += 512) cst[i] = (i < 2048) ? b_gate[i] : (i < 2112) ? g_q[i - 2048] : (i < 2176) ? g_k[i - 2112] : (i < 2208) ? ROPEC[16 * 32 + i - 2176] : ROPES[16 * 32 + i - 2208];
          __syncthreads();
          pg8::EpiG1 E{QO, KB, VB, G0, ROPEC, ROPES, cst};
          pg8::gemm_phase<pg8::EpiG1, true, false>(lds, g, S, E); }
        xcd_split_arrive(BARW + 4096, xbar);
        for (int rep_ = 0; rep_ < REP_P1B; ++rep_)
        { pg8::Gemm g{W1 + (size_t)N1 * DM, XB, DM, DM, DM, 0, (size_t)SEQ * DM, nullptr, 0, 1024, 128, 1 << 30}; pg8::StaticOrder S; S.init(FW / 256, 8, NBATCH, G, bx);
          pg8::EpiFT E{FT};
          pg8::gemm_phase<pg8::EpiFT, true, false>(lds, g, S, E); }
        xcd_split_arrive(BARW + 8192, xbar);
    }

    if (IN(2)) {
        {
            LAS float* scr = (LAS float*)(lds + wave * 16384);
            LAS float* tab = (LAS float*)(lds + 8 * 16384);
            if (tid < 128) { tab[tid] = cospif((float)tid * (1.0f / 64.0f)); tab[128 + tid] = sinpif((float)tid * (1.0f / 64.0f)); }
            __syncthreads();
            const int gw8 = vcu * 8 + wave, NGW8 = G * 8;
            constexpr int IE = 512, IF = 512, IG = 2048, IH = 2048, NLATE = IE + IF + IG + IH;
            for (int it = gw8; it < NLATE; it += NGW8) {
                int r = it;
                if (r < IE) { const int rb = r >> 4, kb = r & 15; p0_transpose_item(w_attn, 1024, 32 * rb, 64 * kb, g_sub, 127, 1.0f - LAMBDA_INIT, WMIX, 32 * rb, 2048, 1024, scr, lane);
                              p0_transpose_item(w_attn, 1024, 32 * rb, 64 * kb, g_sub, 127, 1.0f - LAMBDA_INIT, WMIX2, 32 * rb, 2048, 1024, scr, lane); continue; } r -= IE;
                if (r < IF) { const int rb = r >> 4, kb = r & 15; p0_transpose_item(w_out, 1024, 32 * rb, 64 * kb, nullptr, 0, 1.f, WOUT, 32 * rb, DM, 0, scr, lane); continue; } r -= IF;
                if (r < IG) { const int rb = r >> 4, kb = r & 15; p0_transpose_item(w_up, 4096, 32 * rb, 64 * kb, g_mlp, 1023, 1.f, WUP, 32 * rb, DM, 0, scr, lane); continue; } r -= IG;
                { const int rb = r >> 6, kb = r & 63, drow = 32 * rb, k0 = 64 * kb;
                  p0_transpose_item(w_down, 1024, drow, k0, nullptr, 0, 1.f, WDN + (size_t)(drow >> 8) * (256 * FF) + (size_t)(k0 >> 8) * (256 * 256), drow & 255, 256, (k0 & 255) - k0, scr, lane); }
            }
            for (int it = gw8; it < 1024; it += NGW8) {
                const int pq = it >> 9, gg = (it >> 7) & 3, cb = (it >> 5) & 3, nb = it & 31, r32 = lane & 31, hi = lane >> 5;
                const LAS float* T = tab + pq * 128; const int c = 32 * cb + r32;
                float bv[64];
#pragma unroll
                for (int t = 0; t < 64; ++t) bv[t] = w_four[(size_t)(gg * 128 + 2 * t + hi) * DM + 32 * nb + r32];
                f32x16 acc = f32x16{};
#pragma unroll
                for (int t = 0; t < 64; ++t) acc = __builtin_amdgcn_mfma_f32_32x32x2f32(T[(c * (2 * t + hi)) & 127], bv[t], acc, 0, 0, 0);
                const float sgn = pq ? -(1.0f / 512.0f) : (1.0f / 512.0f);
                bf16_t* orow = WMIX + (size_t)(32 * nb + r32) * 2048 + pq * 512 + gg * 128 + 32 * cb + 4 * hi;
                bf16_t* orow2 = WMIX2 + (orow - WMIX); const unsigned flip = pq ? 0x80008000u : 0u;
#pragma unroll
                for (int q = 0; q < 4; ++q) { u32x2 w; w.x = pg8::cvt_pk_bf16(acc[4 * q] * sgn, acc[4 * q + 1] * sgn); w.y = pg8::cvt_pk_bf16(acc[4 * q + 2] * sgn, acc[4 * q + 3] * sgn); *(u32x2*)(orow + 8 * q) = w;
                    w.x ^= flip; w.y ^= flip; *(u32x2*)(orow2 + 8 * q) = w; }
            }
            __syncthreads();
        }
        xcd_split_wait(BARW + 4096, xbar);
        const float s1 = wave_sum(lam_q1[lane] * lam_k1[lane]), s2 = wave_sum(lam_q2[lane] * lam_k2[lane]);
        const float lam = __expf(s1) - __expf(s2) + LAMBDA_INIT;
        for (int i = 0; ; ++i) { const int L = i * G + vcu, NU = NBATCH * NH * (SEQ / 256); if (L >= NU) break;
            const int bh = L >> 3, qb = L & 7, Ln = L + G, nbh = Ln >> 3;
            att::attn_unit(bh >> 3, bh & 7, qb, i == 0, Ln < NU, nbh >> 3, nbh & 7, QO, KB, VB, lam, (char*)lds_raw); }
        __syncthreads();
        xcd_split_wait(BARW + 8192, xbar);
        for (int rep_ = 0; rep_ < REP_DFT; ++rep_)
        { pg8::Gemm g{DFT, FT, 1024, M, 1024, (size_t)1024 * 1024, 1024, nullptr, 0, 128, 256, NBATCH}; pg8::StaticOrder S; S.init(1024 / 256, FW / 256, 2 * NBATCH, G, (bx + G / 2) % G);
          pg8::EpiDft E{PQ};
          pg8::gemm_phase<pg8::EpiDft, true, false>(lds, g, S, E); }
    }
    SEAM(2);

    if (IN(3)) for (int rep_ = 0; rep_ < REP_P3; ++rep_) {
        pg8::Gemm g{PQ, WMIX, DM, 2048, 2048, 0, 0, QO, 16, 128, 256, 1, WMIX2}; pg8::StaticOrder S; S.init(M / 256, DM / 256, 1, G, bx);
        pg8::EpiMix E{G0, MIXED};
        pg8::gemm_phase<pg8::EpiMix, true, true>(lds, g, S, E);
    }
    SEAM(3);

    if (IN(4)) {
        pg8::Gemm g{MIXED, WOUT, 256, DM, DM, 0, 0, nullptr, 0, 128, 256, 1}; pg8::StaticOrder S; S.init(M / 256, DM / 256, 1, G, bx);
        pg8::EpiOut E{XN, X1B, SSQ};
        pg8::gemm_phase<pg8::EpiOut, true, false>(lds, g, S, E);
    }
    SEAM(4);

    if (IN(5)) for (int rep_ = 0; rep_ < REP_P5; ++rep_) {
        pg8::Gemm g{X1B, WUP, DM, DM, DM, 0, 0, nullptr, 0, 128, 256, 1}; pg8::StaticOrder S; S.init(M / 256, FF / 256, 1, G, bx);
        pg8::EpiUp E{SSQ, UB};
        pg8::gemm_phase<pg8::EpiUp, true, false>(lds, g, S, E);
    }
    SEAM(5);

    if (IN(6)) {
        pg8::Gemm g{UB, WDN, 256, 256, FF, 0, 0, nullptr, 0, 128, 256, 1}; pg8::StaticOrder S; S.init(M / 256, DM / 256, 1, G, bx);
        pg8::EpiDown E{out, X1B};
        pg8::gemm_phase<pg8::EpiDown, true, false>(lds, g, S, E);
    }
#undef IN
#undef SEAM
}

extern "C" void kernel_launch(void* const* d_in, const int* in_sizes, int n_in, void* d_out, int out_size, void* d_ws, size_t ws_size, hipStream_t stream) {
    static int grid = 0;
    if (grid == 0) {
        if (n_in != 19 || out_size != M * DM || ws_size < WS_END) { fprintf(stderr, "kernel_launch: unexpected shapes (n_in %d, out %d, ws %zu)\n", n_in, out_size, ws_size); grid = -1; return; }
        int dev = 0, cus = 0, per_cu = 0;
        if (hipGetDevice(&dev) != hipSuccess || hipDeviceGetAttribute(&cus, hipDeviceAttributeMultiprocessorCount, dev) != hipSuccess) { grid = -1; return; }
        if (hipFuncSetAttribute((const void*)fwd_kernel, hipFuncAttributeMaxDynamicSharedMemorySize, LDS_BYTES) != hipSuccess) { fprintf(stderr, "kernel_launch: hipFuncSetAttribute failed\n"); grid = -1; return; }
        if (hipOccupancyMaxActiveBlocksPerMultiprocessor(&per_cu, (const void*)fwd_kernel, 512, LDS_BYTES) != hipSuccess || per_cu < 1) { fprintf(stderr, "kernel_launch: occupancy query says %d\n", per_cu); per_cu = 1; }
        (void)hipGetLastError();
        grid = cus;
        if (grid % 8 != 0) grid -= grid % 8;
    }
    if (grid < 0) return;
    if (hipMemsetAsync((char*)d_ws + WS_CTL, 0, 65536, stream) != hipSuccess) { fprintf(stderr, "kernel_launch: memset of the barrier words failed\n"); return; }
    Args a{};
    for (int i = 0; i < 19; ++i) a.in[i] = (const float*)d_in[i];
    a.out = (float*)d_out; a.ws = (unsigned char*)d_ws;
#if MK_N_LAUNCHES == 1
    a.ph_lo = 0; a.ph_hi = 7;
    void* kargs[] = {&a};
    hipError_t e = hipLaunchCooperativeKernel((const void*)fwd_kernel, dim3(grid), dim3(512), kargs, LDS_BYTES, stream);
    if (e != hipSuccess) fprintf(stderr, "cooperative launch failed: %s (grid %d)\n", hipGetErrorString(e), grid);
#else
    for (int p = 0; p < 7; ++p) { a.ph_lo = p; a.ph_hi = p + 1; hipLaunchKernelGGL(fwd_kernel, dim3(grid), dim3(512), LDS_BYTES, stream, a); }
#endif
}
```

Before: 2.259 ms.

## Store intermediates in 16x32 chunked tiles and add nontemporal loads/stores

Changes the layout of several intermediate buffers (Q/K/V, gates, mixed output, MLP up activations, W_up) to a 16-row by 32-column chunked tile layout. Each global_load_lds stage then reads contiguous 1KB blocks instead of strided rows, and the GEMM, attention and epilogue addressing are updated to match. W_down goes back to a plain row-major transpose. Streaming buffers also get nontemporal loads and stores to reduce cache pollution. This adds indexing complexity and a risk of layout mismatches between producers and consumers.

```diff
diff --git a/kernel.hip b/kernel.hip
--- a/kernel.hip
+++ b/kernel.hip
@@ -74,7 +74,7 @@
 __host__ __device__ __forceinline__ int perm32(int rho) { const int n = rho >> 4, i = rho & 15; return 8 * (i >> 2) + 4 * n + (i & 3); }
 
 struct Unit { int pm, pn, pb; };
-struct Gemm { const bf16_t* A; const bf16_t* Bt; int lda, ldb, K; size_t bsA, bsB; const bf16_t* A2; int ksplit; int hB, tB, adiv; const bf16_t* Bt2 = nullptr; };
+struct Gemm { const bf16_t* A; const bf16_t* Bt; int lda, ldb, K; size_t bsA, bsB; const bf16_t* A2; int ksplit; int hB, tB, adiv; const bf16_t* Bt2 = nullptr; int bchunk = 0; };
 
 struct StaticOrder {
     int nM, nN, nwg, G, c;
@@ -107,25 +107,24 @@
     unsigned voffA[2], voffB[2];
 #pragma unroll
     for (int i = 0; i < 2; ++i) { int R, C; stage_rc(tid * 16 + i * 8192, R, C); const int Rb = (R & ~31) + perm32(R & 31);
-        voffA[i] = (unsigned)(R * g.lda + C) * 2u; voffB[i] = (unsigned)(Rb * g.ldb + C) * 2u; }
+        voffA[i] = Epi::KSUB ? (unsigned)((((R >> 4) * 8 + (C >> 5)) * 512) + (R & 15) * 32 + (C & 31)) * 2u : (unsigned)(R * g.lda + C) * 2u;
+        voffB[i] = g.bchunk ? (unsigned)((((Rb >> 4) * (g.ldb >> 5) + (C >> 5)) * 512) + (Rb & 15) * 32 + (C & 31)) * 2u : (unsigned)(Rb * g.ldb + C) * 2u; }
     const size_t kstep = (size_t)(BK * 2);
+    const size_t kstepB = g.bchunk ? (size_t)2048 : kstep;
     const size_t hstepA = (size_t)HALF * g.lda * 2, hstepB = (size_t)g.hB * g.ldb * 2;
     const size_t tstepA = 2 * hstepA, tstepB = (size_t)g.tB * g.ldb * 2;
-    [[maybe_unused]] unsigned voffAm[2] = {0u, 0u};
+    [[maybe_unused]] unsigned voffAm[2] = {0u, 0u}, voffA2[2] = {0u, 0u};
     if constexpr (SPLITA) {
 #pragma unroll
-        for (int i = 0; i < 2; ++i) { int R, C; stage_rc(tid * 16 + i * 8192, R, C); voffAm[i] = (unsigned)((HALF - 1 - R) * g.lda + C) * 2u; }
-    }
-    auto kofs = [&](int t) -> size_t { if constexpr (Epi::KBLK) return (size_t)(t >> 2) * (BM * BM * 2) + (size_t)(t & 3) * kstep; else return (size_t)t * kstep; };
+        for (int i = 0; i < 2; ++i) { int R, C; stage_rc(tid * 16 + i * 8192, R, C); voffA2[i] = (unsigned)((((R >> 4) * (g.lda >> 5) + (C >> 5)) * 512) + (R & 15) * 32 + (C & 31)) * 2u; voffAm[i] = (unsigned)((HALF - 1 - R) * g.lda + C) * 2u; }
+    }
+    auto kofs = [&](int t) -> size_t { if constexpr (Epi::KBLK) return (size_t)(t >> 2) * (BM * BM * 2) + (size_t)(t & 3) * (Epi::KSUB ? (size_t)2048 : kstep); else return (size_t)t * kstep; };
     auto mirrored = [&](const Unit& u) -> bool { return SPLITA && (u.pm & 4) != 0; };
     auto baseA1 = [&](const Unit& u) -> const char* {
         if (SPLITA && (u.pm & 4)) return (const char*)g.A + ((size_t)(u.pm & ~7) * BM + (size_t)(2048 - BM * (u.pm & 7) - (HALF - 1))) * g.lda * 2;
         if constexpr (Epi::KBLK) return (const char*)g.A + (size_t)u.pm * ((size_t)BM * g.K * 2);
         return (const char*)g.A + (size_t)u.pm * tstepA + (size_t)(u.pb / g.adiv) * g.bsA * 2; };
-    auto kofsB = [&](int t) -> size_t { if constexpr (Epi::KBLKB) return (size_t)(t >> 2) * (BM * BM * 2) + (size_t)(t & 3) * kstep; else return (size_t)t * kstep; };
-    auto baseB = [&](const Unit& u) -> const char* {
-        if constexpr (Epi::KBLKB) return (const char*)g.Bt + (size_t)u.pn * ((size_t)BM * g.K * 2);
-        return (const char*)((SPLITA && (u.pm & 4)) ? g.Bt2 : g.Bt) + (size_t)u.pn * tstepB + (size_t)u.pb * g.bsB * 2; };
+    auto baseB = [&](const Unit& u) -> const char* { return (const char*)((SPLITA && (u.pm & 4)) ? g.Bt2 : g.Bt) + (size_t)u.pn * tstepB + (size_t)u.pb * g.bsB * 2; };
     const unsigned ldsw = (unsigned)wid * 1024u;
     const int aoff = lds_byte(wr * 64 + fr, fq * 8), boff = lds_byte(wc * 32 + fr, fq * 8);
 #define PG8_SA(b, h) (((b) * 2 + (h)) * HTB)
@@ -159,7 +158,7 @@
       PG8_STAGE(PG8_SB(0, 0), cB, voffB); PG8_STAGE(PG8_SB(0, 1), cB + hstepB, voffB); PG8_STAGE(PG8_SA(0, 0), cA, vo); PG8_STAGE(PG8_SA(0, 1), cAh, vo);
       if (wr == 1) PG8_BAR;
       PG8_WAIT_V(2); PG8_BAR;
-      PG8_STAGE(PG8_SB(1, 0), cB + kstep, voffB); PG8_STAGE(PG8_SA(1, 0), cA + kofs(1), vo); PG8_STAGE(PG8_SB(1, 1), cB + hstepB + kstep, voffB); }
+      PG8_STAGE(PG8_SB(1, 0), cB + kstepB, voffB); PG8_STAGE(PG8_SA(1, 0), cA + kofs(1), vo); PG8_STAGE(PG8_SB(1, 1), cB + hstepB + kstepB, voffB); }
     PG8_WAIT_V(6); PG8_BAR;
     for (;;) {
         const bool has_next = S.next(ui + 1, nxt);
@@ -171,13 +170,14 @@
             if constexpr (Epi::MIDK) { if (t == g.ksplit) E.mid(acc, cur, wr, wc, fr, fq); }
             const char *a1, *a2;
             if constexpr (SPLITA) {
-                a1 = (t + 1 < g.ksplit) ? cA + (size_t)(t + 1) * kstep : cA2 + (size_t)(t + 1 - g.ksplit) * kstep;
-                a2 = last ? nA : ((t + 2 < g.ksplit) ? cA + (size_t)(t + 2) * kstep : cA2 + (size_t)(t + 2 - g.ksplit) * kstep);
+                a1 = (t + 1 < g.ksplit) ? cA + (size_t)(t + 1) * kstep : cA2 + (size_t)(t + 1 - g.ksplit) * 2048;
+                a2 = last ? nA : ((t + 2 < g.ksplit) ? cA + (size_t)(t + 2) * kstep : cA2 + (size_t)(t + 2 - g.ksplit) * 2048);
             } else { a1 = cA + kofs(t + 1); a2 = last ? nA : cA + kofs(t + 2); }
-            const char* b2 = last ? nB : cB + kofsB(t + 2);
-            const char* a3 = a2 + kstep; const char* b3 = b2 + kstep;
+            const char* b2 = last ? nB : cB + (size_t)(t + 2) * kstepB;
+            const bool s2a = SPLITA && (t + 1 >= g.ksplit), s2b = SPLITA && !last && (t + 2 >= g.ksplit);
+            const char* a3 = a2 + ((Epi::KSUB || s2b) ? (size_t)2048 : kstep); const char* b3 = b2 + kstepB;
             const bool m1 = SPLITA && mirC && (t + 1 < g.ksplit), m2 = SPLITA && (last ? mirN : (mirC && (t + 2 < g.ksplit)));
-            const unsigned vo1[2] = {m1 ? voffAm[0] : voffA[0], m1 ? voffAm[1] : voffA[1]}, vo2[2] = {m2 ? voffAm[0] : voffA[0], m2 ? voffAm[1] : voffA[1]};
+            const unsigned vo1[2] = {s2a ? voffA2[0] : m1 ? voffAm[0] : voffA[0], s2a ? voffA2[1] : m1 ? voffAm[1] : voffA[1]}, vo2[2] = {s2b ? voffA2[0] : m2 ? voffAm[0] : voffA[0], s2b ? voffA2[1] : m2 ? voffAm[1] : voffA[1]};
             const char* a1h = m1 ? a1 - hstepA : a1 + hstepA; const char* a2h = m2 ? a2 - hstepA : a2 + hstepA;
             PG8_LDB(B0, 0, 0); PG8_LDB(B1, 0, 1); PG8_SCHED; PG8_LDA(At, 0, 0); PG8_STAGE(PG8_SA(1, 1), a1h, vo1);
             PG8_WAIT_V(8); PG8_WAIT_L(0); PG8_BAR; PG8_MMA(0, 0, At, B0); PG8_MMA(0, 1, At, B1); PG8_BAR; PG8_SCHED;
@@ -218,7 +218,7 @@
 }
 
 struct EpiFT {
-    static constexpr bool KBLKB = false; static constexpr bool KBLK = false; static constexpr bool MIDK = false;
+    static constexpr bool KSUB = false; static constexpr bool KBLK = false; static constexpr bool MIDK = false;
     bf16_t* O;
     __device__ __forceinline__ void mid(Acc&, const Unit&, int, int, int, int) const {}
     __device__ __forceinline__ void operator()(const Acc& acc, const Unit& u, int wr, int wc, int fr, int fq) const {
@@ -232,7 +232,7 @@
     }
 };
 struct EpiDft {
-    static constexpr bool KBLKB = false; static constexpr bool KBLK = false; static constexpr bool MIDK = false;
+    static constexpr bool KSUB = false; static constexpr bool KBLK = false; static constexpr bool MIDK = false;
     bf16_t* O;
     __device__ __forceinline__ void mid(Acc&, const Unit&, int, int, int, int) const {}
     __device__ __forceinline__ void operator()(const Acc& acc, const Unit& u, int wr, int wc, int fr, int fq) const {
@@ -253,7 +253,7 @@
     }
 };
 struct EpiG1 {
-    static constexpr bool KBLKB = false; static constexpr bool KBLK = false; static constexpr bool MIDK = false;
+    static constexpr bool KSUB = false; static constexpr bool KBLK = false; static constexpr bool MIDK = false;
     bf16_t *QO, *KB, *VB, *G0; const float *ropec, *ropes; const LAS float* cst;
     __device__ __forceinline__ void mid(Acc&, const Unit&, int, int, int, int) const {}
     __device__ __forceinline__ void operator()(const Acc& acc, const Unit& u, int wr, int wc, int fr, int fq) const {
@@ -279,8 +279,8 @@
                     const float rinv = __builtin_amdgcn_rsqf(ss * (1.0f / 64.0f) + EPS) * sc;
                     const f32x4 y00 = a0 * rinv * gl0, y01 = a1 * rinv * gl1, y10 = b0 * rinv * gh0, y11 = b1 * rinv * gh1;
                     const f32x4 o00 = y00 * c0 - y10 * s0, o01 = y01 * c1 - y11 * s1, o10 = y10 * c0 + y00 * s0, o11 = y11 * c1 + y01 * s1;
-                    bf16_t* rowp = dst + (size_t)row * DM;
-                    *(u32x4*)(rowp) = pack8(o00, o01); *(u32x4*)(rowp + 32) = pack8(o10, o11);
+                    bf16_t* rowp = (isq ? QO : KB) + ((size_t)(row >> 4) * 32 + hm * 2) * 512 + (row & 15) * 32 + 8 * fq;
+                    __builtin_nontemporal_store(pack8(o00, o01), (u32x4*)(rowp)); __builtin_nontemporal_store(pack8(o10, o11), (u32x4*)(rowp + 512));
                 }
                 asm volatile("" ::: "memory");
             }
@@ -289,9 +289,9 @@
 #pragma unroll
             for (int ai = 0; ai < 2; ++ai)
 #pragma unroll
-                for (int m = 0; m < 4; ++m) { bf16_t* rowp = VB + (size_t)(row0 + ai * HALF + m * 16) * DM + col0;
-#pragma unroll
-                    for (int bj = 0; bj < 2; ++bj) *(u32x4*)(rowp + bj * HALF) = pack8(acc[ai][bj][m][0], acc[ai][bj][m][1]); }
+                for (int m = 0; m < 4; ++m) { const int vrow = row0 + ai * HALF + m * 16; bf16_t* rowp = VB + ((size_t)(vrow >> 4) * 32 + (col0 >> 5)) * 512 + (vrow & 15) * 32 + (col0 & 31);
+#pragma unroll
+                    for (int bj = 0; bj < 2; ++bj) __builtin_nontemporal_store(pack8(acc[ai][bj][m][0], acc[ai][bj][m][1]), (u32x4*)(rowp + bj * (4 * 512))); }
         } else {
             const int col0 = (pn - 12) * 128 + wc * 32 + 8 * fq;
             const f32x4 ba0 = *(const LAS f32x4*)(cst + col0), ba1 = *(const LAS f32x4*)(cst + col0 + 4), bb0 = *(const LAS f32x4*)(cst + 1024 + col0), bb1 = *(const LAS f32x4*)(cst + 1024 + col0 + 4);
@@ -301,7 +301,7 @@
 #pragma unroll
                 for (int m = 0; m < 4; ++m) {
                     const int grow = row0 + ai * HALF + m * 16;
-                    const size_t off = (size_t)(grow >> 8) * (BM * DM) + (size_t)(col0 >> 7) * (BM * 128) + (size_t)(grow & (BM - 1)) * 128 + (col0 & 127);
+                    const size_t off = ((size_t)(grow >> 4) * 32 + (col0 >> 5)) * 512 + (grow & 15) * 32 + (col0 & 31);
                     f32x4 z0[2] = {acc[ai][0][m][0] + ba0, acc[ai][0][m][1] + ba1}, z1[2] = {acc[ai][1][m][0] + bb0, acc[ai][1][m][1] + bb1};
                     u32x4 w = {0u, 0u, 0u, 0u}; const float C255 = 1.0f / 255.0f;
 #pragma unroll
@@ -311,13 +311,13 @@
                             const float e0 = __builtin_amdgcn_exp2f(fminf(z0[n][e] * NL2E, 40.f)), e1 = __builtin_amdgcn_exp2f(fminf(z1[n][e] * NL2E, 40.f));
                             const float q0 = fmaxf(__builtin_amdgcn_rcpf(__builtin_fmaf(e0, C255, C255)) + 0.5f, 1.0f), q1 = __builtin_amdgcn_rcpf(__builtin_fmaf(e1, C255, C255)) + 0.5f;
                             w[n] = __builtin_amdgcn_cvt_pk_u8_f32(q0, (unsigned)e, w[n]); w[2 + n] = __builtin_amdgcn_cvt_pk_u8_f32(q1, (unsigned)e, w[2 + n]); }
-                    *(u32x4*)(G0 + off) = w;
+                    __builtin_nontemporal_store(w, (u32x4*)(G0 + off));
                 }
         }
     }
 };
 struct EpiMix {
-    static constexpr bool KBLKB = false; static constexpr bool KBLK = false; static constexpr bool MIDK = true;
+    static constexpr bool KSUB = false; static constexpr bool KBLK = false; static constexpr bool MIDK = true;
     const bf16_t* G0; bf16_t* O;
     template <int MODE> __device__ __forceinline__ void scale(Acc& acc, const Unit& u, int wr, int wc, int fr, int fq) const {
         int row0 = u.pm * BM + wr * 64 + fr; const int col0 = u.pn * BM + wc * 32 + 8 * fq;
@@ -329,9 +329,9 @@
             for (int m = 0; m < 4; ++m)
 #pragma unroll
                 for (int bj = 0; bj < 2; ++bj) { const int grow = row0 + ai * HALF + m * 16, gcol = col0 + bj * HALF;
-                    const bf16_t* gp = G0 + (size_t)(grow >> 8) * (BM * DM) + (size_t)(gcol >> 7) * (BM * 128) + (size_t)(grow & (BM - 1)) * 128 + (gcol & 127);
+                    const bf16_t* gp = G0 + ((size_t)(grow >> 4) * 32 + (gcol >> 5)) * 512 + (grow & 15) * 32 + (gcol & 31);
                     if (MODE == 0) gv[ai][m][bj] = *(const u32x4*)gp;
-                    else { const u32x2 h = *(const u32x2*)gp; gv[ai][m][bj] = (u32x4){h.x, h.y, 0u, 0u}; } }
+                    else { const u32x2 h = __builtin_nontemporal_load((const u32x2*)gp); gv[ai][m][bj] = (u32x4){h.x, h.y, 0u, 0u}; } }
         asm volatile("" ::: "memory");
 #pragma unroll
         for (int ai = 0; ai < 2; ++ai)
@@ -354,13 +354,13 @@
 #pragma unroll
         for (int ai = 0; ai < 2; ++ai)
 #pragma unroll
-            for (int m = 0; m < 4; ++m) { bf16_t* rowp = O + (size_t)u.pm * (BM * DM) + (size_t)u.pn * (BM * BM) + (size_t)((row0 + ai * HALF + m * 16) & (BM - 1)) * BM + (col0 & (BM - 1));
-#pragma unroll
-                for (int bj = 0; bj < 2; ++bj) *(u32x4*)(rowp + bj * HALF) = pack8(acc[ai][bj][m][0], acc[ai][bj][m][1]); }
+            for (int m = 0; m < 4; ++m) { bf16_t* rowp = O + (size_t)u.pm * (BM * DM) + (size_t)u.pn * (BM * BM) + (size_t)((((row0 + ai * HALF + m * 16) & (BM - 1)) >> 4) * 8 + wc) * 512 + fr * 32 + 8 * fq;
+#pragma unroll
+                for (int bj = 0; bj < 2; ++bj) *(u32x4*)(rowp + bj * (4 * 512)) = pack8(acc[ai][bj][m][0], acc[ai][bj][m][1]); }
     }
 };
 struct EpiOut {
-    static constexpr bool KBLKB = false; static constexpr bool KBLK = true;  static constexpr bool MIDK = false;
+    static constexpr bool KSUB = true;  static constexpr bool KBLK = true;  static constexpr bool MIDK = false;
     const float* xn; bf16_t* X1B; float* ssq;
     __device__ __forceinline__ void mid(Acc&, const Unit&, int, int, int, int) const {}
     __device__ __forceinline__ void operator()(const Acc& acc, const Unit& u, int wr, int wc, int fr, int fq) const {
@@ -389,7 +389,7 @@
     }
 };
 struct EpiUp {
-    static constexpr bool KBLKB = false; static constexpr bool KBLK = false; static constexpr bool MIDK = false;
+    static constexpr bool KSUB = false; static constexpr bool KBLK = false; static constexpr bool MIDK = false;
     const float* ssq; bf16_t* U;
     __device__ __forceinline__ void mid(Acc&, const Unit&, int, int, int, int) const {}
     __device__ __forceinline__ void operator()(const Acc& acc, const Unit& u, int wr, int wc, int fr, int fq) const {
@@ -399,17 +399,17 @@
 #pragma unroll
             for (int m = 0; m < 4; ++m) {
                 const int row = row0 + ai * HALF + m * 16; const float rinv = __builtin_amdgcn_rsqf(ssq[row] * (1.0f / DM) + EPS);
-                bf16_t* rowp = U + (size_t)u.pm * (BM * FF) + (size_t)u.pn * (BM * BM) + (size_t)(row & (BM - 1)) * BM + (col0 & (BM - 1));
+                bf16_t* rowp = U + (size_t)u.pm * (BM * FF) + (size_t)u.pn * (BM * BM) + (size_t)(((row & (BM - 1)) >> 4) * 8 + wc) * 512 + fr * 32 + 8 * fq;
 #pragma unroll
                 for (int bj = 0; bj < 2; ++bj) { f32x4 v0 = acc[ai][bj][m][0] * rinv, v1 = acc[ai][bj][m][1] * rinv;
 #pragma unroll
                     for (int e = 0; e < 4; ++e) { const float a = fmaxf(v0[e], 0.f), b = fmaxf(v1[e], 0.f); v0[e] = a * a; v1[e] = b * b; }
-                    *(u32x4*)(rowp + bj * HALF) = pack8(v0, v1); }
+                    __builtin_nontemporal_store(pack8(v0, v1), (u32x4*)(rowp + bj * (4 * 512))); }
             }
     }
 };
 struct EpiDown {
-    static constexpr bool KBLKB = true; static constexpr bool KBLK = true; static constexpr bool MIDK = false;
+    static constexpr bool KSUB = true; static constexpr bool KBLK = true; static constexpr bool MIDK = false;
     float* out; const bf16_t* X1B;
     __device__ __forceinline__ void mid(Acc&, const Unit&, int, int, int, int) const {}
     __device__ __forceinline__ void operator()(const Acc& acc, const Unit& u, int wr, int wc, int fr, int fq) const {
@@ -425,7 +425,7 @@
             for (int m = 0; m < 4; ++m)
 #pragma unroll
                 for (int bj = 0; bj < 2; ++bj) { float* rowp = out + (size_t)(row0 + ai * HALF + m * 16) * DM + col0 + bj * HALF; f32x4 a, b; unpack8(xv[m][bj], a, b);
-                    *(f32x4*)(rowp) = a + acc[ai][bj][m][0]; *(f32x4*)(rowp + 4) = b + acc[ai][bj][m][1]; }
+                    __builtin_nontemporal_store(a + acc[ai][bj][m][0], (f32x4*)(rowp)); __builtin_nontemporal_store(b + acc[ai][bj][m][1], (f32x4*)(rowp + 4)); }
             asm volatile("" ::: "memory");
         }
     }
@@ -455,9 +455,9 @@
     const int lane = tid & 63, r32 = lane & 31, hi = lane >> 5; const int wid = __builtin_amdgcn_readfirstlane(tid >> 6);
     const long rowbase = (long)b * SEQ; const int q0 = qb * QB;
     const unsigned lds0 = (unsigned)(uintptr_t)shm;
-    const long klane = (long)lane * DM + wid * 8;
-    const long vlane = (long)(16 * (wid & 3) + (lane >> 2)) * DM + (wid >> 2) * 32 + (lane & 3) * 8;
-    const bf16_t* vsrc0 = V + rowbase * DM + h * 128 + vlane;
+    const long klane = (long)((lane >> 4) * 32 + (wid >> 2)) * 512 + (lane & 15) * 32 + (wid & 3) * 8;
+    const long vlane = (long)((wid & 3) * 32 + (wid >> 2)) * 512 + (lane >> 2) * 32 + (lane & 3) * 8;
+    const bf16_t* vsrc0 = V + rowbase * DM + h * 2048 + vlane;
     const unsigned vdst = lds0 + LDS_V + wid * 1024, kdst = lds0 + LDS_K + wid * 1024;
     const lds_cptr shm3 = (lds_cptr)shm;
     const lds_cptr vp0 = shm3 + LDS_V + ((lane >> 4) & 1) * 32 + (lane & 3) * 8 + (4 * hi + ((lane & 15) >> 2)) * 64;
@@ -466,14 +466,14 @@
 #pragma unroll 1
     for (int map = 0; map < 2; ++map) {
         const int hm = 2 * h + map;
-        const bf16_t* ksrc = K + rowbase * DM + hm * 64 + klane;
-        const bf16_t* Qw = QO + (rowbase + q0 + wid * 32) * DM + hm * 64;
+        const bf16_t* ksrc = K + rowbase * DM + hm * 1024 + klane;
+        const bf16_t* Qw = QO + (rowbase + q0 + wid * 32) * DM + hm * 1024;
         bf16x8 qr[4];
 #pragma unroll
-        for (int d0 = 0; d0 < 4; ++d0) qr[d0] = *reinterpret_cast<const bf16x8*>(&Qw[(long)r32 * DM + d0 * 16 + hi * 8]);
+        for (int d0 = 0; d0 < 4; ++d0) qr[d0] = *reinterpret_cast<const bf16x8*>(&Qw[(long)((r32 >> 4) * 32 + (d0 >> 1)) * 512 + (r32 & 15) * 32 + (d0 & 1) * 16 + hi * 8]);
 #define DMA_K(t, slot) glds16(ksrc + (long)(t) * KVBLK * DM, (unsigned)__builtin_amdgcn_readfirstlane(kdst + (slot) * KSLOT))
 #define DMA_V(t, slot) do { glds16(vsrc0 + (long)(t) * KVBLK * DM, (unsigned)__builtin_amdgcn_readfirstlane(vdst + (slot) * VSLOT)); \
-        glds16(vsrc0 + (long)(t) * KVBLK * DM + 64, (unsigned)__builtin_amdgcn_readfirstlane(vdst + (slot) * VSLOT + 8192)); } while (0)
+        glds16(vsrc0 + (long)(t) * KVBLK * DM + 1024, (unsigned)__builtin_amdgcn_readfirstlane(vdst + (slot) * VSLOT + 8192)); } while (0)
         if (map == 0 && first) { DMA_K(0, 0); DMA_V(0, 0); DMA_K(1, 1); DMA_K(2, 2); }
         float l_reg = 0.f;
 #pragma unroll
@@ -582,9 +582,9 @@
         asm volatile("s_waitcnt lgkmcnt(0)\n\ts_barrier" ::: "memory");
         ATT_SB();
         if (map == 0 || has_next) {
-            const bf16_t* nk = (map == 0) ? ksrc + 64 : K + (long)nb * SEQ * DM + (2 * nh) * 64 + klane;
-            const bf16_t* nv = (map == 0) ? vsrc0 : V + (long)nb * SEQ * DM + nh * 128 + vlane;
-            glds16(nk, (unsigned)__builtin_amdgcn_readfirstlane(kdst)); glds16(nv, (unsigned)__builtin_amdgcn_readfirstlane(vdst)); glds16(nv + 64, (unsigned)__builtin_amdgcn_readfirstlane(vdst + 8192));
+            const bf16_t* nk = (map == 0) ? ksrc + 1024 : K + (long)nb * SEQ * DM + (2 * nh) * 1024 + klane;
+            const bf16_t* nv = (map == 0) ? vsrc0 : V + (long)nb * SEQ * DM + nh * 2048 + vlane;
+            glds16(nk, (unsigned)__builtin_amdgcn_readfirstlane(kdst)); glds16(nv, (unsigned)__builtin_amdgcn_readfirstlane(vdst)); glds16(nv + 1024, (unsigned)__builtin_amdgcn_readfirstlane(vdst + 8192));
             glds16(nk + (long)KVBLK * DM, (unsigned)__builtin_amdgcn_readfirstlane(kdst + KSLOT)); glds16(nk + 2L * KVBLK * DM, (unsigned)__builtin_amdgcn_readfirstlane(kdst + 2 * KSLOT)); }
         ATT_SB();
         { auto rr = __builtin_amdgcn_permlane32_swap(__float_as_uint(l_reg), __float_as_uint(l_reg), false, false); l_reg = __uint_as_float(rr[0]) + __uint_as_float(rr[1]); }
@@ -630,9 +630,9 @@
 #pragma unroll
                 for (int r = 0; r < 16; ++r) { const unsigned pk = pg8::cvt_pk_bf16(o[d0][r] * ssr[r], 0.f); stg[crow(r, ehi) * 128 + d0 * 32 + er32] = (bf16_t)(pk & 0xffffu); }
             asm volatile("s_waitcnt lgkmcnt(0)" ::: "memory");
-            bf16_t* Ow = QO + (rowbase + q0 + wid * 32) * DM + h * 128;
-#pragma unroll
-            for (int i = 0; i < 8; ++i) { const int row = i * 4 + (elane >> 4), ch = elane & 15; const u32x4 v = *(const u32x4*)(stg + row * 128 + ch * 8); *(u32x4*)(Ow + (long)row * DM + ch * 8) = v; }
+            bf16_t* Ow = QO + (rowbase + q0 + wid * 32) * DM + h * 2048;
+#pragma unroll
+            for (int i = 0; i < 8; ++i) { const int row = i * 4 + (elane >> 4), ch = elane & 15; const u32x4 v = *(const u32x4*)(stg + row * 128 + ch * 8); *(u32x4*)(Ow + (long)((row >> 4) * 32 + (ch >> 2)) * 512 + (row & 15) * 32 + (ch & 3) * 8) = v; }
             asm volatile("s_waitcnt lgkmcnt(0)" ::: "memory");
         }
     }
@@ -649,10 +649,10 @@
     for (int o = 1; o < 64; o <<= 1) v += __shfl_xor(v, o);
     return v;
 }
-__device__ __forceinline__ void p0_transpose_item(const float* src, int ldn, int scol0, int k0, const float* ks, int kmask, float cs, bf16_t* dst, int drow0, int dld, int dk0, LAS float* scr, int lane) {
+__device__ __forceinline__ void p0_transpose_item(const float* src, int ldn, int scol0, int k0, const float* ks, int kmask, float cs, bf16_t* dst, int drow0, int dld, int dk0, LAS float* scr, int lane, bool chunk = false, bool nts = false) {
     f32x4 v[8]; float sc[8];
 #pragma unroll
-    for (int i = 0; i < 8; ++i) { const int kk = 8 * i + (lane >> 3); v[i] = *(const f32x4*)(src + (size_t)(k0 + kk) * ldn + scol0 + (lane & 7) * 4); sc[i] = ks ? ks[(k0 + kk) & kmask] * cs : cs; }
+    for (int i = 0; i < 8; ++i) { const int kk = 8 * i + (lane >> 3); v[i] = __builtin_nontemporal_load((const f32x4*)(src + (size_t)(k0 + kk) * ldn + scol0 + (lane & 7) * 4)); sc[i] = ks ? ks[(k0 + kk) & kmask] * cs : cs; }
 #pragma unroll
     for (int i = 0; i < 8; ++i) { const int kk = 8 * i + (lane >> 3); LAS float* d = scr + kk * 33 + (lane & 7) * 4; d[0] = v[i][0] * sc[i]; d[1] = v[i][1] * sc[i]; d[2] = v[i][2] * sc[i]; d[3] = v[i][3] * sc[i]; }
     asm volatile("s_waitcnt lgkmcnt(0)" ::: "memory");
@@ -660,7 +660,9 @@
 #pragma unroll
     for (int j = 0; j < 4; ++j) { const int n = (lane >> 3) + 8 * j; const LAS float* s = scr + (8 * c) * 33 + n;
         u32x4 o; o.x = pg8::cvt_pk_bf16(s[0 * 33], s[1 * 33]); o.y = pg8::cvt_pk_bf16(s[2 * 33], s[3 * 33]); o.z = pg8::cvt_pk_bf16(s[4 * 33], s[5 * 33]); o.w = pg8::cvt_pk_bf16(s[6 * 33], s[7 * 33]);
-        *(u32x4*)(dst + (size_t)(drow0 + n) * dld + dk0 + k0 + 8 * c) = o; }
+        const int drow = drow0 + n, dcol = dk0 + k0 + 8 * c;
+        u32x4* dp = (u32x4*)(dst + (chunk ? ((size_t)(drow >> 4) * (dld >> 5) + (dcol >> 5)) * 512 + (drow & 15) * 32 + (dcol & 31) : (size_t)drow * dld + dcol));
+        if (nts) __builtin_nontemporal_store(o, dp); else *dp = o; }
     asm volatile("s_waitcnt lgkmcnt(0)" ::: "memory");
 }
 __device__ const double ROPE_F[32] = {
@@ -822,14 +824,14 @@
             f32x4 v[4], w[4], nv[4], nw[4];
             { const f32x4* a = xrowp(gw); const f32x4* b = xrowp(gw + NGW);
 #pragma unroll
-              for (int j = 0; j < 4; ++j) { nv[j] = a[64 * j]; nw[j] = b[64 * j]; } }
+              for (int j = 0; j < 4; ++j) { nv[j] = __builtin_nontemporal_load(a + 64 * j); nw[j] = __builtin_nontemporal_load(b + 64 * j); } }
             for (int m = gw; m < M; m += 2 * NGW) {
                 const int m2 = m + NGW, mn = m + 2 * NGW;
 #pragma unroll
                 for (int j = 0; j < 4; ++j) { v[j] = nv[j]; w[j] = nw[j]; }
                 if (mn < M) { const f32x4* a = xrowp(mn); const f32x4* b = xrowp(mn + NGW);
 #pragma unroll
-                    for (int j = 0; j < 4; ++j) { nv[j] = a[64 * j]; nw[j] = b[64 * j]; } }
+                    for (int j = 0; j < 4; ++j) { nv[j] = __builtin_nontemporal_load(a + 64 * j); nw[j] = __builtin_nontemporal_load(b + 64 * j); } }
                 float s0 = 0.f, s1 = 0.f;
 #pragma unroll
                 for (int j = 0; j < 4; ++j) { s0 += (v[j].x * v[j].x + v[j].y * v[j].y) + (v[j].z * v[j].z + v[j].w * v[j].w); s1 += (w[j].x * w[j].x + w[j].y * w[j].y) + (w[j].z * w[j].z + w[j].w * w[j].w); }
@@ -871,12 +873,11 @@
             constexpr int IE = 512, IF = 512, IG = 2048, IH = 2048, NLATE = IE + IF + IG + IH;
             for (int it = gw8; it < NLATE; it += NGW8) {
                 int r = it;
-                if (r < IE) { const int rb = r >> 4, kb = r & 15; p0_transpose_item(w_attn, 1024, 32 * rb, 64 * kb, g_sub, 127, 1.0f - LAMBDA_INIT, WMIX, 32 * rb, 2048, 1024, scr, lane);
-                              p0_transpose_item(w_attn, 1024, 32 * rb, 64 * kb, g_sub, 127, 1.0f - LAMBDA_INIT, WMIX2, 32 * rb, 2048, 1024, scr, lane); continue; } r -= IE;
-                if (r < IF) { const int rb = r >> 4, kb = r & 15; p0_transpose_item(w_out, 1024, 32 * rb, 64 * kb, nullptr, 0, 1.f, WOUT, 32 * rb, DM, 0, scr, lane); continue; } r -= IF;
-                if (r < IG) { const int rb = r >> 4, kb = r & 15; p0_transpose_item(w_up, 4096, 32 * rb, 64 * kb, g_mlp, 1023, 1.f, WUP, 32 * rb, DM, 0, scr, lane); continue; } r -= IG;
-                { const int rb = r >> 6, kb = r & 63, drow = 32 * rb, k0 = 64 * kb;
-                  p0_transpose_item(w_down, 1024, drow, k0, nullptr, 0, 1.f, WDN + (size_t)(drow >> 8) * (256 * FF) + (size_t)(k0 >> 8) * (256 * 256), drow & 255, 256, (k0 & 255) - k0, scr, lane); }
+                if (r < IE) { const int rb = r >> 4, kb = r & 15; p0_transpose_item(w_attn, 1024, 32 * rb, 64 * kb, g_sub, 127, 1.0f - LAMBDA_INIT, WMIX, 32 * rb, 2048, 1024, scr, lane, false, true);
+                              p0_transpose_item(w_attn, 1024, 32 * rb, 64 * kb, g_sub, 127, 1.0f - LAMBDA_INIT, WMIX2, 32 * rb, 2048, 1024, scr, lane, false, true); continue; } r -= IE;
+                if (r < IF) { const int rb = r >> 4, kb = r & 15; p0_transpose_item(w_out, 1024, 32 * rb, 64 * kb, nullptr, 0, 1.f, WOUT, 32 * rb, DM, 0, scr, lane, false, true); continue; } r -= IF;
+                if (r < IG) { const int rb = r >> 4, kb = r & 15; p0_transpose_item(w_up, 4096, 32 * rb, 64 * kb, g_mlp, 1023, 1.f, WUP, 32 * rb, DM, 0, scr, lane, true, true); continue; } r -= IG;
+                { const int rb = r >> 6, kb = r & 63; p0_transpose_item(w_down, 1024, 32 * rb, 64 * kb, nullptr, 0, 1.f, WDN, 32 * rb, FF, 0, scr, lane, false, true); }
             }
             for (int it = gw8; it < 1024; it += NGW8) {
                 const int pq = it >> 9, gg = (it >> 7) & 3, cb = (it >> 5) & 3, nb = it & 31, r32 = lane & 31, hi = lane >> 5;
@@ -926,14 +927,14 @@
     SEAM(4);
 
     if (IN(5)) for (int rep_ = 0; rep_ < REP_P5; ++rep_) {
-        pg8::Gemm g{X1B, WUP, DM, DM, DM, 0, 0, nullptr, 0, 128, 256, 1}; pg8::StaticOrder S; S.init(M / 256, FF / 256, 1, G, bx);
+        pg8::Gemm g{X1B, WUP, DM, DM, DM, 0, 0, nullptr, 0, 128, 256, 1, nullptr, 1}; pg8::StaticOrder S; S.init(M / 256, FF / 256, 1, G, bx);
         pg8::EpiUp E{SSQ, UB};
         pg8::gemm_phase<pg8::EpiUp, true, false>(lds, g, S, E);
     }
     SEAM(5);
 
     if (IN(6)) {
-        pg8::Gemm g{UB, WDN, 256, 256, FF, 0, 0, nullptr, 0, 128, 256, 1}; pg8::StaticOrder S; S.init(M / 256, DM / 256, 1, G, bx);
+        pg8::Gemm g{UB, WDN, 256, FF, FF, 0, 0, nullptr, 0, 128, 256, 1}; pg8::StaticOrder S; S.init(M / 256, DM / 256, 1, G, bx);
         pg8::EpiDown E{out, X1B};
         pg8::gemm_phase<pg8::EpiDown, true, false>(lds, g, S, E);
     }
```

Result: faster. 2.176 ms, median of 2 (-3.7%).
